# Kernel tuning notes

Hardware: AMD Instinct MI355X
Metric: run time of the kernel (lower is better)

Reference implementation:

```python
"""Hybrid diffusion / flow-matching backbone over latent tokens with an un-noised context prefix.

Inputs:
  x     (BATCH, SEQ, D_MODEL)     noisy latent tokens, flattened grid (row = t // GRID_W, col = t % GRID_W)
  c     (BATCH, D_MODEL)          per-sample conditioning vector (timestep + pooled condition)
  ctx   (BATCH, CTX_LEN, D_MODEL) context tokens (no grid, no position)
  c_ctx (D_MODEL,)                learned constant modulation vector for context tokens
  per-layer parameters stacked along a leading DEPTH axis.
Output: (BATCH, SEQ, D_MODEL) final-RMSNorm latent stream.

Per layer (shared by context and latent tokens):
  half-step SwiGLU  ->  parallel head groups [multi-head latent attention | bidirectional S5]
  ->  half-step SwiGLU; every sub-layer is pre-RMSNorm + adaLN shift/scale/gate.
Context tokens read only context tokens; latent tokens read all context and all latent tokens.
"""
import math
import jax, jax.numpy as jnp
from jax import lax

D_MODEL = 1024
BATCH = 8
SEQ = 4096
DEPTH = 1

GRID_W = 64
CTX_LEN = 256
N_MOD = 9
D_FF = 2816
MLA_HEADS = 12
QK_NOPE = 64
QK_ROPE = 32
V_HEAD = 64
Q_RANK = 256
KV_RANK = 128
MLA_WIDTH = MLA_HEADS * V_HEAD
SSM_GROUPS = 16
SSM_CH = 16
SSM_WIDTH = SSM_GROUPS * SSM_CH
SSM_STATE = 64
D_MIX = MLA_WIDTH + SSM_WIDTH
D_IN = Q_RANK + KV_RANK + QK_ROPE + SSM_WIDTH
ROPE_BASE = 10000.0
ATTN_SCALE = (QK_NOPE + QK_ROPE) ** -0.5
Q_BLOCK = 128
EPS = 1e-6
DT_MIN = 1e-3
DT_MAX = 1e-1


def rmsnorm(x, g):
    xf = x.astype(jnp.float32)
    y = xf * lax.rsqrt(jnp.mean(xf * xf, axis=-1, keepdims=True) + EPS)
    return (y * g.astype(jnp.float32)).astype(x.dtype)


def adaln(cvec, w_mod, b_mod):
    m = jax.nn.silu(cvec) @ w_mod + b_mod
    m = m.reshape(cvec.shape[0], 1, N_MOD, D_MODEL)
    return [m[:, :, i] for i in range(N_MOD)]


def modulate(x, g, shift, scale):
    return rmsnorm(x, g) * (1.0 + scale) + shift


def swiglu(h, w_gu, w_down):
    gate, up = jnp.split(h @ w_gu, 2, axis=-1)
    return (jax.nn.silu(gate) * up) @ w_down


def axial_rope_tables(n_tokens, dtype):
    rows = n_tokens // GRID_W
    row = jnp.repeat(jnp.arange(rows), GRID_W).astype(jnp.float32)
    col = jnp.tile(jnp.arange(GRID_W), rows).astype(jnp.float32)
    per_axis = QK_ROPE // 2
    inv_freq = ROPE_BASE ** (-jnp.arange(0, per_axis, 2, dtype=jnp.float32) / per_axis)
    ang = jnp.concatenate([row[:, None] * inv_freq, col[:, None] * inv_freq], axis=-1)
    return jnp.cos(ang).astype(dtype), jnp.sin(ang).astype(dtype)


def apply_rope(t, cos, sin):
    tp = t.reshape(t.shape[:-1] + (t.shape[-1] // 2, 2))
    t1, t2 = tp[..., 0], tp[..., 1]
    return jnp.stack([t1 * cos - t2 * sin, t1 * sin + t2 * cos], axis=-1).reshape(t.shape)


def project(h, w_in, g_cq, w_uq, g_ckv, w_ukv):
    bsz, n = h.shape[:2]
    p = h @ w_in
    c_q, c_kv, k_rope, u = jnp.split(p, [Q_RANK, Q_RANK + KV_RANK, Q_RANK + KV_RANK + QK_ROPE], axis=-1)
    q = (rmsnorm(c_q, g_cq) @ w_uq).reshape(bsz, n, MLA_HEADS, QK_NOPE + QK_ROPE)
    kv = (rmsnorm(c_kv, g_ckv) @ w_ukv).reshape(bsz, n, MLA_HEADS, QK_NOPE + V_HEAD)
    q_nope, q_rope = jnp.split(q, [QK_NOPE], axis=-1)
    k_nope, v = jnp.split(kv, [QK_NOPE], axis=-1)
    return q_nope, q_rope, k_nope, v, k_rope, u


def attend(q_nope, q_rope, k_nope, k_rope, v):
    s = (jnp.einsum('bqhd,bkhd->bhqk', q_nope, k_nope)
         + jnp.einsum('bqhr,bkr->bhqk', q_rope, k_rope)).astype(jnp.float32) * ATTN_SCALE
    p = jax.nn.softmax(s, axis=-1).astype(v.dtype)
    return jnp.einsum('bhqk,bkhd->bqhd', p, v)


def latent_attention(q_nope, q_rope, k_nope, k_rope, v):
    bsz, n = q_nope.shape[:2]
    nblk = n // Q_BLOCK

    def blocks(t):
        return t.reshape((bsz, nblk, Q_BLOCK) + t.shape[2:]).swapaxes(0, 1)

    o = lax.map(lambda q: attend(q[0], q[1], k_nope, k_rope, v), (blocks(q_nope), blocks(q_rope)))
    return o.swapaxes(0, 1).reshape(bsz, n, MLA_WIDTH)


def s5_discretize(lam_re, lam_im, log_dt, b_re, b_im):
    dt = jnp.exp(log_dt.astype(jnp.float32))[:, None]
    lr = jnp.minimum(lam_re.astype(jnp.float32), -1e-4)
    li = lam_im.astype(jnp.float32)
    mag = jnp.exp(lr * dt)
    ar, ai = mag * jnp.cos(li * dt), mag * jnp.sin(li * dt)
    den = lr * lr + li * li
    fr = ((ar - 1.0) * lr + ai * li) / den
    fi = (ai * lr - (ar - 1.0) * li) / den
    br, bi = b_re.astype(jnp.float32), b_im.astype(jnp.float32)
    bbr = fr[..., None] * br - fi[..., None] * bi
    bbi = fr[..., None] * bi + fi[..., None] * br
    return ar, ai, bbr, bbi


def complex_scan(ar, ai, br, bi, reverse):
    n = br.shape[1]
    a_r = jnp.broadcast_to(ar, (1, n) + ar.shape)
    a_i = jnp.broadcast_to(ai, (1, n) + ai.shape)

    def combine(e1, e2):
        a1r, a1i, b1r, b1i = e1
        a2r, a2i, b2r, b2i = e2
        return (a2r * a1r - a2i * a1i, a2r * a1i + a2i * a1r,
                a2r * b1r - a2i * b1i + b2r, a2r * b1i + a2i * b1r + b2i)

    return lax.associative_scan(combine, (a_r, a_i, br, bi), reverse=reverse, axis=1)


def s5_drive(u, bbr, bbi):
    return jnp.einsum('btgc,gpc->btgp', u, bbr), jnp.einsum('btgc,gpc->btgp', u, bbi)


def s5_readout(xr, xi, c_re, c_im):
    return (jnp.einsum('btgp,gcp->btgc', xr, c_re.astype(jnp.float32))
            - jnp.einsum('btgp,gcp->btgc', xi, c_im.astype(jnp.float32)))


def s5_glu(y, w_glu, dtype):
    bsz, n = y.shape[:2]
    z = jax.nn.gelu(y.reshape(bsz, n, SSM_WIDTH))
    a, g = jnp.split(z @ w_glu.astype(jnp.float32), 2, axis=-1)
    return (a * jax.nn.sigmoid(g)).astype(dtype)


def s5_branch(u_c, u_x, lam_re, lam_im, log_dt, b_re, b_im, c_re, c_im, d_skip, w_glu, with_ctx_out):
    bsz = u_x.shape[0]
    uc = u_c.reshape(bsz, u_c.shape[1], SSM_GROUPS, SSM_CH).astype(jnp.float32)
    ux = u_x.reshape(bsz, u_x.shape[1], SSM_GROUPS, SSM_CH).astype(jnp.float32)
    dsk = d_skip.reshape(SSM_GROUPS, SSM_CH).astype(jnp.float32)
    y_x = ux * dsk
    y_c = uc * dsk
    for d, rev in ((0, False), (1, True)):
        ar, ai, bbr, bbi = s5_discretize(lam_re[d], lam_im[d], log_dt[d], b_re[d], b_im[d])
        bcr, bci = s5_drive(uc, bbr, bbi)
        _, _, xcr, xci = complex_scan(ar, ai, bcr, bci, rev)
        end = 0 if rev else -1
        h0r, h0i = xcr[:, end][:, None], xci[:, end][:, None]
        bxr, bxi = s5_drive(ux, bbr, bbi)
        apr, api, xr, xi = complex_scan(ar, ai, bxr, bxi, rev)
        xr, xi = xr + apr * h0r - api * h0i, xi + apr * h0i + api * h0r
        y_x = y_x + s5_readout(xr, xi, c_re[d], c_im[d])
        if with_ctx_out:
            y_c = y_c + s5_readout(xcr, xci, c_re[d], c_im[d])
    out_x = s5_glu(y_x, w_glu, u_x.dtype)
    out_c = s5_glu(y_c, w_glu, u_c.dtype) if with_ctx_out else None
    return out_x, out_c


def hybrid_mixer(hx, hc, cos, sin, w_in, g_cq, w_uq, g_ckv, w_ukv, lam_re, lam_im, log_dt,
                 b_re, b_im, c_re, c_im, d_skip, w_glu, g_mla_out, g_ssm_out, w_out, with_ctx_out):
    bsz, n = hx.shape[:2]
    qn_x, qr_x, kn_x, v_x, kr_x, u_x = project(hx, w_in, g_cq, w_uq, g_ckv, w_ukv)
    qn_c, qr_c, kn_c, v_c, kr_c, u_c = project(hc, w_in, g_cq, w_uq, g_ckv, w_ukv)
    qr_x = apply_rope(qr_x, cos[:, None, :], sin[:, None, :])
    kr_x = apply_rope(kr_x, cos, sin)
    kn_all = jnp.concatenate([kn_c, kn_x], axis=1)
    kr_all = jnp.concatenate([kr_c, kr_x], axis=1)
    v_all = jnp.concatenate([v_c, v_x], axis=1)
    attn_x = latent_attention(qn_x, qr_x, kn_all, kr_all, v_all)
    ssm_x, ssm_c = s5_branch(u_c, u_x, lam_re, lam_im, log_dt, b_re, b_im, c_re, c_im,
                             d_skip, w_glu, with_ctx_out)
    out_x = jnp.concatenate([rmsnorm(attn_x, g_mla_out), rmsnorm(ssm_x, g_ssm_out)], axis=-1) @ w_out
    out_c = None
    if with_ctx_out:
        attn_c = attend(qn_c, qr_c, kn_c, kr_c, v_c).reshape(bsz, hc.shape[1], MLA_WIDTH)
        out_c = jnp.concatenate([rmsnorm(attn_c, g_mla_out), rmsnorm(ssm_c, g_ssm_out)], axis=-1) @ w_out
    return out_x, out_c


def setup_inputs(seed: int = 0) -> dict:
    key = jax.random.key(seed)
    ks = jax.random.split(key, 32)
    f32 = jnp.float32
    L = DEPTH

    def nrm(k, shape, s):
        return jax.random.normal(k, shape, f32) * s

    def gain(k, shape):
        return 1.0 + 0.01 * jax.random.normal(k, shape, f32)

    n_idx = jnp.arange(SSM_STATE, dtype=f32)
    ssm_shape = (L, 2, SSM_GROUPS, SSM_STATE)
    return {
        "x": nrm(ks[0], (BATCH, SEQ, D_MODEL), 1.0),
        "c": nrm(ks[1], (BATCH, D_MODEL), 1.0),
        "ctx": nrm(ks[2], (BATCH, CTX_LEN, D_MODEL), 1.0),
        "c_ctx": nrm(ks[3], (D_MODEL,), 1.0),
        "w_mod": nrm(ks[4], (L, D_MODEL, N_MOD * D_MODEL), 0.5 * D_MODEL ** -0.5),
        "b_mod": nrm(ks[5], (L, N_MOD * D_MODEL), 0.01),
        "g_ffn1": gain(ks[6], (L, D_MODEL)),
        "w_gu1": nrm(ks[7], (L, D_MODEL, 2 * D_FF), D_MODEL ** -0.5),
        "w_down1": nrm(ks[8], (L, D_FF, D_MODEL), D_FF ** -0.5),
        "g_mix": gain(ks[9], (L, D_MODEL)),
        "w_in": nrm(ks[10], (L, D_MODEL, D_IN), D_MODEL ** -0.5),
        "g_cq": gain(ks[11], (L, Q_RANK)),
        "w_uq": nrm(ks[12], (L, Q_RANK, MLA_HEADS * (QK_NOPE + QK_ROPE)), Q_RANK ** -0.5),
        "g_ckv": gain(ks[13], (L, KV_RANK)),
        "w_ukv": nrm(ks[14], (L, KV_RANK, MLA_HEADS * (QK_NOPE + V_HEAD)), KV_RANK ** -0.5),
        "lam_re": -0.5 + nrm(ks[15], ssm_shape, 0.01),
        "lam_im": math.pi * n_idx + nrm(ks[16], ssm_shape, 0.01),
        "log_dt": jax.random.uniform(ks[17], (L, 2, SSM_GROUPS), f32, math.log(DT_MIN), math.log(DT_MAX)),
        "b_re": nrm(ks[18], (L, 2, SSM_GROUPS, SSM_STATE, SSM_CH), (2 * SSM_CH) ** -0.5),
        "b_im": nrm(ks[19], (L, 2, SSM_GROUPS, SSM_STATE, SSM_CH), (2 * SSM_CH) ** -0.5),
        "c_re": nrm(ks[20], (L, 2, SSM_GROUPS, SSM_CH, SSM_STATE), SSM_STATE ** -0.5),
        "c_im": nrm(ks[21], (L, 2, SSM_GROUPS, SSM_CH, SSM_STATE), SSM_STATE ** -0.5),
        "d_skip": nrm(ks[22], (L, SSM_WIDTH), 1.0),
        "w_glu": nrm(ks[23], (L, SSM_WIDTH, 2 * SSM_WIDTH), SSM_WIDTH ** -0.5),
        "g_mla_out": gain(ks[24], (L, MLA_WIDTH)),
        "g_ssm_out": gain(ks[25], (L, SSM_WIDTH)),
        "w_out": nrm(ks[26], (L, D_MIX, D_MODEL), D_MIX ** -0.5),
        "g_ffn2": gain(ks[27], (L, D_MODEL)),
        "w_gu2": nrm(ks[28], (L, D_MODEL, 2 * D_FF), D_MODEL ** -0.5),
        "w_down2": nrm(ks[29], (L, D_FF, D_MODEL), D_FF ** -0.5),
        "g_final": gain(ks[30], (D_MODEL,)),
    }


def reference(x, c, ctx, c_ctx, w_mod, b_mod, g_ffn1, w_gu1, w_down1, g_mix, w_in, g_cq, w_uq,
              g_ckv, w_ukv, lam_re, lam_im, log_dt, b_re, b_im, c_re, c_im, d_skip, w_glu,
              g_mla_out, g_ssm_out, w_out, g_ffn2, w_gu2, w_down2, g_final):
    cos, sin = axial_rope_tables(x.shape[1], x.dtype)
    for l in range(DEPTH):
        last = l == DEPTH - 1
        mx = adaln(c, w_mod[l], b_mod[l])
        mc = adaln(c_ctx[None], w_mod[l], b_mod[l])
        x = x + 0.5 * mx[2] * swiglu(modulate(x, g_ffn1[l], mx[0], mx[1]), w_gu1[l], w_down1[l])
        ctx = ctx + 0.5 * mc[2] * swiglu(modulate(ctx, g_ffn1[l], mc[0], mc[1]), w_gu1[l], w_down1[l])
        hx = modulate(x, g_mix[l], mx[3], mx[4])
        hc = modulate(ctx, g_mix[l], mc[3], mc[4])
        mix_x, mix_c = hybrid_mixer(hx, hc, cos, sin, w_in[l], g_cq[l], w_uq[l], g_ckv[l], w_ukv[l],
                                    lam_re[l], lam_im[l], log_dt[l], b_re[l], b_im[l], c_re[l], c_im[l],
                                    d_skip[l], w_glu[l], g_mla_out[l], g_ssm_out[l], w_out[l],
                                    not last)
        x = x + mx[5] * mix_x
        x = x + 0.5 * mx[8] * swiglu(modulate(x, g_ffn2[l], mx[6], mx[7]), w_gu2[l], w_down2[l])
        if not last:
            ctx = ctx + mc[5] * mix_c
            ctx = ctx + 0.5 * mc[8] * swiglu(modulate(ctx, g_ffn2[l], mc[6], mc[7]), w_gu2[l], w_down2[l])
    return rmsnorm(x, g_final)
```

## Files before the change

### kernel.hip

```cpp
#include <hip/hip_runtime.h>
#include <hip/hip_cooperative_groups.h>
#include <cstdio>
#include <cstdint>
namespace cg = cooperative_groups;

#ifndef MK_ONE_LAUNCH
#define MK_ONE_LAUNCH 1
#endif

constexpr int DM = 1024, NB = 8, SEQ = 4096, CTXL = 256, NLAT = NB * SEQ, NCTX = NB * CTXL, MT = NLAT + NCTX;
constexpr int DFF = 2816, NMODV = 9 * DM;
constexpr int NH = 12, DQK = 96, DV = 64, SKV = CTXL + SEQ;
constexpr int DINP = 768;
constexpr float EPS = 1e-6f;
constexpr float QSCALE = 0.10206207261596577f * 1.4426950408889634f;
constexpr int SG = 16, SC = 16, SP = 64, CH = 64;
constexpr int AUR = 768, AUK = 1280;

__device__ __forceinline__ int tid_fresh() { int t = threadIdx.x; asm volatile("" : "+v"(t)); return t; }
namespace pg8 {
#define PG8_LAS __attribute__((address_space(3)))
typedef unsigned short bf16_t;
typedef short bf16x8 __attribute__((ext_vector_type(8)));
typedef float f32x4 __attribute__((ext_vector_type(4)));
typedef float f32x2 __attribute__((ext_vector_type(2)));
typedef unsigned u32x4 __attribute__((ext_vector_type(4)));
constexpr int BM = 256, BK = 64, HALF = 128, HTB = HALF * BK * 2, STAGE_BYTES = 8 * HTB, NXCD = 8, WGM = 8;
__host__ __device__ __forceinline__ int lds_byte(int r, int c) { const int st = (r >> 4) * 2 + (c >> 5), rr = r & 15, cc = c & 31, ob = rr * 64 + cc * 2; return st * 1024 + (ob ^ (((ob >> 9) & 1) << 5)); }
__host__ __device__ __forceinline__ void stage_rc(int b, int& R, int& C) { const int st = b / 1024, sb = b % 1024, swz = sb ^ (((sb >> 9) & 1) << 5); R = (st >> 1) * 16 + swz / 64; C = (st & 1) * 32 + (swz % 64) / 2; }
__host__ __device__ __forceinline__ int perm32(int rho) { const int n = rho >> 4, i = rho & 15; return 8 * (i >> 2) + 4 * n + (i & 3); }
struct Unit { int pm, pn; };
struct Gemm { const bf16_t* A; const bf16_t* Bt; int K, lda, ldb; };
struct StaticOrder {
    int nM, nN, nwg, G, c;
    __device__ void init(int M, int N, int G_, int c_) { nM = M / BM; nN = N / BM; nwg = nM * nN; G = G_; c = c_; }
    __device__ bool next(int i, Unit& u) const {
        const long L = (long)i * G + c; if (L >= nwg) return false;
        int wgid = (int)L; { const int q = nwg / NXCD, r = nwg % NXCD, xcd = wgid % NXCD, off = wgid / NXCD; wgid = (xcd < r ? xcd * (q + 1) : r * (q + 1) + (xcd - r) * q) + off; }
        const int nig = WGM * nN, gid = wgid / nig, fm = gid * WGM, gsz = (nM - fm) < WGM ? (nM - fm) : WGM;
        u.pm = fm + ((wgid % nig) % gsz); u.pn = (wgid % nig) / gsz; return true;
    }
};
struct OrderE { int G, c; __device__ bool next(int i, Unit& u) const { const int L = i * G + c; if (L >= SG * 3) return false; const int g = L / 3; u.pm = 3 * g + L % 3; u.pn = g; return true; } };
struct OrderY { int G, c; __device__ bool next(int i, Unit& u) const { const int L = i * G + c; if (L >= SG * 8) return false; const int g = L >> 3, r = L & 7; u.pm = 3 * g + (r >> 2); u.pn = 4 * g + (r & 3); return true; } };

__device__ __forceinline__ unsigned cvt_pk_bf16(float lo, float hi) { unsigned r; asm volatile("v_cvt_pk_bf16_f32 %0, %1, %2" : "=v"(r) : "v"(lo), "v"(hi)); return r; }

template <class Epi, class Sched, bool ALIGN_EPI>
__device__ __forceinline__ void gemm_phase(PG8_LAS unsigned char* lds, const Gemm g, const Sched& S, const Epi& E) {
    const int tid = tid_fresh(), wid = __builtin_amdgcn_readfirstlane(tid >> 6), lane = tid & 63, wr = wid >> 2, wc = wid & 3, fr = lane & 15, fq = lane >> 4;
    int K_ = g.K; asm volatile("" : "+s"(K_));
    const int K = K_, nt = K / BK;
    unsigned voffA[2], voffB[2];
#pragma unroll
    for (int i = 0; i < 2; ++i) { int R, C; stage_rc(tid * 16 + i * 8192, R, C); const int Rb = Epi::PERM ? ((R & ~31) + perm32(R & 31)) : R;
        voffA[i] = (unsigned)(R * g.lda + C) * 2u; voffB[i] = (unsigned)(Rb * g.ldb + C) * 2u; }
    const size_t kstep = (size_t)(BK * 2);
    const size_t hA = (size_t)HALF * g.lda * 2, hB = (size_t)HALF * g.ldb * 2, tA = 2 * hA, tB = 2 * hB;
    const unsigned ldsw = (unsigned)wid * 1024u;
    const int aoff = lds_byte(wr * 64 + fr, fq * 8), boff = lds_byte(wc * 32 + fr, fq * 8);
#define PG8_SA(b, h) (((b) * 2 + (h)) * HTB)
#define PG8_SB(b, h) ((4 + (b) * 2 + (h)) * HTB)
#define PG8_STAGE(bufoff, gbase, voff) do { _Pragma("unroll") for (int _i = 0; _i < 2; ++_i) \
        __builtin_amdgcn_global_load_lds((const unsigned*)((const char*)(gbase) + (voff)[_i]), (PG8_LAS unsigned*)(lds + (bufoff) + ldsw + _i * 8192), 16, 0, 0); } while (0)
#define PG8_LDA(dst, b, h) do { _Pragma("unroll") for (int m = 0; m < 4; ++m) _Pragma("unroll") for (int k = 0; k < 2; ++k) dst[m][k] = *(const PG8_LAS bf16x8*)(lds + PG8_SA(b, h) + aoff + m * 2048 + k * 1024); } while (0)
#define PG8_LDB(dst, b, h) do { _Pragma("unroll") for (int n = 0; n < 2; ++n) _Pragma("unroll") for (int k = 0; k < 2; ++k) dst[n][k] = *(const PG8_LAS bf16x8*)(lds + PG8_SB(b, h) + boff + n * 2048 + k * 1024); } while (0)
#define PG8_MMA(ai, bj, At, Bt) do { __builtin_amdgcn_s_setprio(1); _Pragma("unroll") for (int m = 0; m < 4; ++m) _Pragma("unroll") for (int n = 0; n < 2; ++n) _Pragma("unroll") for (int k = 0; k < 2; ++k) \
        acc[ai][bj][m][n] = __builtin_amdgcn_mfma_f32_16x16x32_bf16(Bt[n][k], At[m][k], acc[ai][bj][m][n], 0, 0, 0); __builtin_amdgcn_s_setprio(0); } while (0)
#define PG8_WAIT_V(n) asm volatile("s_waitcnt vmcnt(" #n ")" ::: "memory")
#define PG8_WAIT_L(n) asm volatile("s_waitcnt lgkmcnt(" #n ")" ::: "memory")
#define PG8_BAR __builtin_amdgcn_s_barrier()
#define PG8_SCHED __builtin_amdgcn_sched_barrier(0)
    Unit cur, nxt; int ui = 0;
    if (!S.next(0, cur)) return;
    f32x4 acc[2][2][4][2];
#pragma unroll
    for (int a = 0; a < 2; ++a)
#pragma unroll
        for (int b = 0; b < 2; ++b)
#pragma unroll
            for (int m = 0; m < 4; ++m)
#pragma unroll
                for (int n = 0; n < 2; ++n) acc[a][b][m][n] = (f32x4){0.f, 0.f, 0.f, 0.f};
    bf16x8 At[4][2], B0[2][2], B1[2][2];
    const char* cA = (const char*)g.A + (size_t)cur.pm * tA; const char* cB = (const char*)g.Bt + (size_t)cur.pn * tB;
    PG8_STAGE(PG8_SB(0, 0), cB, voffB); PG8_STAGE(PG8_SB(0, 1), cB + hB, voffB); PG8_STAGE(PG8_SA(0, 0), cA, voffA); PG8_STAGE(PG8_SA(0, 1), cA + hA, voffA);
    if (wr == 1) PG8_BAR;
    PG8_WAIT_V(2); PG8_BAR;
    PG8_STAGE(PG8_SB(1, 0), cB + kstep, voffB); PG8_STAGE(PG8_SA(1, 0), cA + kstep, voffA); PG8_STAGE(PG8_SB(1, 1), cB + hB + kstep, voffB);
    PG8_WAIT_V(6); PG8_BAR;
    for (;;) {
        const bool has_next = S.next(ui + 1, nxt);
        const char* nA = has_next ? (const char*)g.A + (size_t)nxt.pm * tA : cA; const char* nB = has_next ? (const char*)g.Bt + (size_t)nxt.pn * tB : cB;
        for (int t = 0; t < nt; t += 2) {
            const bool last = (t == nt - 2);
            const char* a1 = cA + (size_t)(t + 1) * kstep;
            const char* a2 = last ? nA : cA + (size_t)(t + 2) * kstep; const char* b2 = last ? nB : cB + (size_t)(t + 2) * kstep;
            const char* a3 = a2 + kstep; const char* b3 = b2 + kstep;
            PG8_LDB(B0, 0, 0); PG8_LDB(B1, 0, 1); PG8_SCHED; PG8_LDA(At, 0, 0); PG8_STAGE(PG8_SA(1, 1), a1 + hA, voffA);
            PG8_WAIT_V(8); PG8_WAIT_L(0); PG8_BAR; PG8_MMA(0, 0, At, B0); PG8_MMA(0, 1, At, B1); PG8_BAR; PG8_SCHED;
            PG8_LDA(At, 0, 1); PG8_STAGE(PG8_SB(0, 0), b2, voffB); PG8_STAGE(PG8_SB(0, 1), b2 + hB, voffB); PG8_STAGE(PG8_SA(0, 0), a2, voffA);
            PG8_WAIT_V(8); PG8_WAIT_L(0); PG8_BAR; PG8_MMA(1, 0, At, B0); PG8_MMA(1, 1, At, B1); PG8_BAR; PG8_SCHED;
            PG8_LDB(B0, 1, 0); PG8_LDB(B1, 1, 1); PG8_SCHED; PG8_LDA(At, 1, 0); PG8_STAGE(PG8_SA(0, 1), a2 + hA, voffA);
            PG8_WAIT_V(8); PG8_WAIT_L(0); PG8_BAR; PG8_MMA(0, 0, At, B0); PG8_MMA(0, 1, At, B1); PG8_BAR; PG8_SCHED;
            PG8_LDA(At, 1, 1); PG8_STAGE(PG8_SB(1, 0), b3, voffB); PG8_STAGE(PG8_SB(1, 1), b3 + hB, voffB); PG8_STAGE(PG8_SA(1, 0), a3, voffA);
            PG8_WAIT_V(8); PG8_WAIT_L(0); PG8_BAR; PG8_MMA(1, 0, At, B0); PG8_MMA(1, 1, At, B1); PG8_BAR; PG8_SCHED;
        }
        if constexpr (ALIGN_EPI) { if (wr == 0) PG8_BAR; }
        E(acc, cur, wr, wc, fr, fq);
        if (!has_next) break;
#pragma unroll
        for (int a = 0; a < 2; ++a)
#pragma unroll
            for (int b = 0; b < 2; ++b)
#pragma unroll
                for (int m = 0; m < 4; ++m)
#pragma unroll
                    for (int n = 0; n < 2; ++n) acc[a][b][m][n] = (f32x4){0.f, 0.f, 0.f, 0.f};
        cur = nxt; cA = nA; cB = nB; ++ui;
        if constexpr (ALIGN_EPI) { if (wr == 1) PG8_BAR; }
    }
    PG8_WAIT_V(0);
    if constexpr (!ALIGN_EPI) { if (wr == 0) PG8_BAR; }
    PG8_BAR;
#undef PG8_SA
#undef PG8_SB
#undef PG8_STAGE
#undef PG8_LDA
#undef PG8_LDB
#undef PG8_MMA
#undef PG8_WAIT_V
#undef PG8_WAIT_L
#undef PG8_BAR
#undef PG8_SCHED
}

__device__ __forceinline__ float sigmoidf_fast(float x) { return __builtin_amdgcn_rcpf(1.0f + __builtin_amdgcn_exp2f(-1.4426950408889634f * x)); }

struct EpiSwiGLU {
    static constexpr bool PERM = true;
    bf16_t* H; int ldh;
    __device__ __forceinline__ void operator()(const f32x4 (&acc)[2][2][4][2], const Unit& u, int wr, int wc, int fr, int fq) const {
        const int row0 = u.pm * BM + wr * 64 + fr, col0 = u.pn * HALF + wc * 32 + 8 * fq;
#pragma unroll
        for (int ai = 0; ai < 2; ++ai)
#pragma unroll
            for (int m = 0; m < 4; ++m) { bf16_t* rowp = H + (size_t)(row0 + ai * HALF + m * 16) * ldh + col0;
                float h[8];
#pragma unroll
                for (int n = 0; n < 2; ++n)
#pragma unroll
                    for (int j = 0; j < 4; ++j) { const float gt = acc[ai][0][m][n][j], up = acc[ai][1][m][n][j]; h[4 * n + j] = gt * sigmoidf_fast(gt) * up; }
                u32x4 w; w.x = cvt_pk_bf16(h[0], h[1]); w.y = cvt_pk_bf16(h[2], h[3]); w.z = cvt_pk_bf16(h[4], h[5]); w.w = cvt_pk_bf16(h[6], h[7]);
                *(u32x4*)rowp = w; }
    }
};
struct EpiResid {
    static constexpr bool PERM = false;
    const float* base; float* out; const float* cbase; float* cout; const float* gate; float coef;
    __device__ __forceinline__ void operator()(const f32x4 (&acc)[2][2][4][2], const Unit& u, int wr, int wc, int fr, int fq) const {
        const bool isc = u.pm >= NLAT / BM; const int mrow = isc ? NB : (u.pm >> 4);
        const float* bs = isc ? cbase - (size_t)NLAT * DM : base; float* os = isc ? cout - (size_t)NLAT * DM : out;
        const int row0 = u.pm * BM + wr * 64 + fr, col0 = u.pn * BM + wc * 32 + 4 * fq;
        f32x4 gv[2][2];
#pragma unroll
        for (int bj = 0; bj < 2; ++bj)
#pragma unroll
            for (int n = 0; n < 2; ++n) gv[bj][n] = *(const f32x4*)(gate + (size_t)mrow * NMODV + col0 + bj * HALF + n * 16) * coef;
#pragma unroll
        for (int ai = 0; ai < 2; ++ai)
#pragma unroll
            for (int m = 0; m < 4; ++m) { const size_t off = (size_t)(row0 + ai * HALF + m * 16) * DM + col0;
#pragma unroll
                for (int bj = 0; bj < 2; ++bj)
#pragma unroll
                    for (int n = 0; n < 2; ++n) { const f32x4 b = *(const f32x4*)(bs + off + bj * HALF + n * 16); *(f32x4*)(os + off + bj * HALF + n * 16) = b + gv[bj][n] * acc[ai][bj][m][n]; } }
    }
};
struct EpiF32 {
    static constexpr bool PERM = false;
    float* C; int ldc; int tile_cols;
    __device__ __forceinline__ void operator()(const f32x4 (&acc)[2][2][4][2], const Unit& u, int wr, int wc, int fr, int fq) const {
        const int row0 = u.pm * BM + wr * 64 + fr, col0 = (tile_cols ? 0 : u.pn * BM) + wc * 32 + 4 * fq;
#pragma unroll
        for (int ai = 0; ai < 2; ++ai)
#pragma unroll
            for (int m = 0; m < 4; ++m) { float* rowp = C + (size_t)(row0 + ai * HALF + m * 16) * ldc + col0;
#pragma unroll
                for (int bj = 0; bj < 2; ++bj)
#pragma unroll
                    for (int n = 0; n < 2; ++n) *(f32x4*)(rowp + bj * HALF + n * 16) = acc[ai][bj][m][n]; }
    }
};
struct EpiQ {
    static constexpr bool PERM = true;
    bf16_t* Q; const float* rope;
    __device__ __forceinline__ void operator()(const f32x4 (&acc)[2][2][4][2], const Unit& u, int wr, int wc, int fr, int fq) const {
        const int row0 = u.pm * BM + wr * 64 + fr, b = row0 >> 12, t0 = row0 & (SEQ - 1);
#pragma unroll
        for (int bj = 0; bj < 2; ++bj) { const int col8 = u.pn * BM + bj * HALF + wc * 32 + 8 * fq; if (col8 >= NH * DQK) continue;
            const int h = col8 / DQK, d = col8 - h * DQK; const bool rp = d >= 64;
            const unsigned qoff = (unsigned)((((b * NH + h) * SEQ + t0) * DQK + d) * 2);
            const unsigned roff = (unsigned)((t0 * 16 + (rp ? ((d - 64) >> 1) : 0)) * 8);
#pragma unroll
            for (int ai = 0; ai < 2; ++ai)
#pragma unroll
                for (int m = 0; m < 4; ++m) { const unsigned dr = (unsigned)(ai * HALF + m * 16);
                    float v[8];
#pragma unroll
                    for (int n = 0; n < 2; ++n)
#pragma unroll
                        for (int j = 0; j < 4; ++j) v[4 * n + j] = acc[ai][bj][m][n][j] * QSCALE;
                    if (rp) { const float* cs = (const float*)((const char*)rope + (roff + dr * 128u)); const f32x4 c0 = *(const f32x4*)cs, c1 = *(const f32x4*)(cs + 4);
                        const float cc[4] = {c0[0], c0[2], c1[0], c1[2]}, ss[4] = {c0[1], c0[3], c1[1], c1[3]};
#pragma unroll
                        for (int i = 0; i < 4; ++i) { const float t1 = v[2 * i], t2 = v[2 * i + 1]; v[2 * i] = t1 * cc[i] - t2 * ss[i]; v[2 * i + 1] = t1 * ss[i] + t2 * cc[i]; } }
                    u32x4 w; w.x = cvt_pk_bf16(v[0], v[1]); w.y = cvt_pk_bf16(v[2], v[3]); w.z = cvt_pk_bf16(v[4], v[5]); w.w = cvt_pk_bf16(v[6], v[7]);
                    *(u32x4*)((char*)Q + (qoff + dr * (unsigned)(DQK * 2))) = w; asm volatile("" ::: "memory"); } }
    }
};
struct EpiKV {
    static constexpr bool PERM = true;
    bf16_t* Kf; bf16_t* Vf;
    __device__ __forceinline__ void operator()(const f32x4 (&acc)[2][2][4][2], const Unit& u, int wr, int wc, int fr, int fq) const {
        const int row0 = u.pm * BM + wr * 64 + fr; const bool isc = u.pm >= NLAT / BM; int b, key0;
        if (isc) { const int r = row0 - NLAT; b = r >> 8; key0 = r & (CTXL - 1); } else { b = row0 >> 12; key0 = CTXL + (row0 & (SEQ - 1)); }
        const bool isk = wc < 2; const int d = (wc & 1) * 32 + 8 * fq;
        char* basep = isk ? (char*)Kf : (char*)Vf; const unsigned rs = isk ? (unsigned)(DQK * 2) : (unsigned)(DV * 2);
#pragma unroll
        for (int bj = 0; bj < 2; ++bj) { const int h = u.pn * 2 + bj;
            const unsigned off = (unsigned)((b * NH + h) * SKV + key0) * rs + (unsigned)(d * 2);
#pragma unroll
            for (int ai = 0; ai < 2; ++ai)
#pragma unroll
                for (int m = 0; m < 4; ++m) { const unsigned dr = (unsigned)(ai * HALF + m * 16);
                    const f32x4 v0 = acc[ai][bj][m][0], v1 = acc[ai][bj][m][1];
                    u32x4 w; w.x = cvt_pk_bf16(v0[0], v0[1]); w.y = cvt_pk_bf16(v0[2], v0[3]); w.z = cvt_pk_bf16(v1[0], v1[1]); w.w = cvt_pk_bf16(v1[2], v1[3]);
                    *(u32x4*)(basep + (off + dr * rs)) = w; asm volatile("" ::: "memory"); } }
    }
};
struct EpiY {
    static constexpr bool PERM = true;
    bf16_t* Zs;
    __device__ __forceinline__ void operator()(const f32x4 (&acc)[2][2][4][2], const Unit& u, int wr, int wc, int fr, int fq) const {
        const int g = u.pn >> 2, rl0 = (u.pm - 3 * g) * BM + wr * 64 + fr;
#pragma unroll
        for (int bj = 0; bj < 2; ++bj) { const int coll = (u.pn & 3) * BM + bj * HALF + wc * 32 + 8 * fq, t = coll >> 4, co8 = coll & 15;
#pragma unroll
            for (int ai = 0; ai < 2; ++ai)
#pragma unroll
                for (int m = 0; m < 4; ++m) { const int rl = rl0 + ai * HALF + m * 16, b = rl >> 6, k = rl & 63; const size_t tok = (size_t)b * SEQ + k * CH + t;
                    float z[8];
#pragma unroll
                    for (int n = 0; n < 2; ++n)
#pragma unroll
                        for (int j = 0; j < 4; ++j) { const float x = acc[ai][bj][m][n][j]; const float in = 1.5957691216057308f * (x + 0.044715f * x * x * x); z[4 * n + j] = x * sigmoidf_fast(in); }
                    u32x4 w; w.x = cvt_pk_bf16(z[0], z[1]); w.y = cvt_pk_bf16(z[2], z[3]); w.z = cvt_pk_bf16(z[4], z[5]); w.w = cvt_pk_bf16(z[6], z[7]);
                    *(u32x4*)(Zs + tok * 256 + g * 16 + co8) = w; } }
    }
};
struct EpiGLU {
    static constexpr bool PERM = true;
    bf16_t* O; int ldo; int coff;
    __device__ __forceinline__ void operator()(const f32x4 (&acc)[2][2][4][2], const Unit& u, int wr, int wc, int fr, int fq) const {
        const int row0 = u.pm * BM + wr * 64 + fr, col0 = coff + u.pn * HALF + wc * 32 + 8 * fq;
#pragma unroll
        for (int ai = 0; ai < 2; ++ai)
#pragma unroll
            for (int m = 0; m < 4; ++m) { bf16_t* rowp = O + (size_t)(row0 + ai * HALF + m * 16) * ldo + col0;
                float h[8];
#pragma unroll
                for (int n = 0; n < 2; ++n)
#pragma unroll
                    for (int j = 0; j < 4; ++j) h[4 * n + j] = acc[ai][0][m][n][j] * sigmoidf_fast(acc[ai][1][m][n][j]);
                u32x4 w; w.x = cvt_pk_bf16(h[0], h[1]); w.y = cvt_pk_bf16(h[2], h[3]); w.z = cvt_pk_bf16(h[4], h[5]); w.w = cvt_pk_bf16(h[6], h[7]);
                *(u32x4*)rowp = w; }
    }
};
}

namespace att {
using bf16x8 = __attribute__((ext_vector_type(8))) short;
using s16x4  = __attribute__((ext_vector_type(4))) short;
using f32x16 = __attribute__((ext_vector_type(16))) float;
using u32x4  = __attribute__((ext_vector_type(4))) unsigned;
constexpr int NW = 8, QBLK = 32, KVBLK = 64, NT = SKV / KVBLK;
constexpr int KROW = 208;
constexpr int SHM_K = KVBLK * KROW, SHM_V = KVBLK * DV * 2;
constexpr int OFF_V = 0, OFF_K = 2 * SHM_V, OFF_WS = OFF_K + 2 * SHM_K, OFF_OST = OFF_WS + NW * 64 * 4, LDS_BYTES = OFF_OST + NW * 4096;
constexpr float THRL = 8.0f;
#define SBAR() __builtin_amdgcn_sched_barrier(0)
__device__ __forceinline__ int crow(int r, int hi) { return (r & 3) + 8 * (r >> 2) + 4 * hi; }
__device__ __forceinline__ unsigned cvtpk(float lo, float hi) { unsigned r; asm volatile("v_cvt_pk_bf16_f32 %0, %1, %2" : "=v"(r) : "v"(lo), "v"(hi)); return r; }
__device__ __forceinline__ void partialSM(f32x16& p0, f32x16& p1, float& m_reg, float& alpha) {
  float pmax = p0[0];
#pragma unroll
  for (int r = 1; r < 16; ++r) pmax = fmaxf(pmax, p0[r]);
#pragma unroll
  for (int r = 0; r < 16; ++r) pmax = fmaxf(pmax, p1[r]);
  { auto rr = __builtin_amdgcn_permlane32_swap(__float_as_uint(pmax), __float_as_uint(pmax), false, false);
    pmax = fmaxf(__uint_as_float(rr[0]), __uint_as_float(rr[1])); }
  float mn;
  if (__builtin_expect(__all(pmax - m_reg <= THRL), 1)) { mn = m_reg; alpha = 1.f; }
  else { mn = fmaxf(m_reg, pmax); alpha = __builtin_amdgcn_exp2f(m_reg - mn); m_reg = mn; }
#pragma unroll
  for (int r = 0; r < 16; ++r) { p0[r] -= mn; p1[r] -= mn; }
#pragma unroll
  for (int r = 0; r < 16; ++r) p0[r] = __builtin_amdgcn_exp2f(p0[r]);
}
__device__ __forceinline__ void finishSM(f32x16& p0, f32x16& p1, float alpha, float& l_reg, bf16x8& pa0, bf16x8& pa1, bf16x8& pa2, bf16x8& pa3) {
#pragma unroll
  for (int r = 0; r < 16; ++r) p1[r] = __builtin_amdgcn_exp2f(p1[r]);
  float ps = 0;
#pragma unroll
  for (int r = 0; r < 16; ++r) ps += p0[r];
#pragma unroll
  for (int r = 0; r < 16; ++r) ps += p1[r];
  { auto rr = __builtin_amdgcn_permlane32_swap(__float_as_uint(ps), __float_as_uint(ps), false, false);
    ps = __uint_as_float(rr[0]) + __uint_as_float(rr[1]); }
  l_reg = l_reg * alpha + ps;
#define PK4(P, BASE, OUT) do { unsigned a0 = cvtpk(P[BASE + 0], P[BASE + 1]), a1 = cvtpk(P[BASE + 2], P[BASE + 3]);   \
    unsigned b0 = cvtpk(P[BASE + 4], P[BASE + 5]), b1 = cvtpk(P[BASE + 6], P[BASE + 7]);                              \
    auto r0 = __builtin_amdgcn_permlane32_swap(a0, b0, false, false); auto r1 = __builtin_amdgcn_permlane32_swap(a1, b1, false, false); \
    u32x4 w = {r0[0], r1[0], r0[1], r1[1]}; OUT = *reinterpret_cast<bf16x8*>(&w); } while (0)
  PK4(p0, 0, pa0); PK4(p0, 8, pa1); PK4(p1, 0, pa2); PK4(p1, 8, pa3);
#undef PK4
}
__device__ __forceinline__ void qkt(f32x16& p0, f32x16& p1, const char* Ks, const bf16x8* qr, int r32, int hi) {
  p0 = f32x16{}; p1 = f32x16{};
#pragma unroll
  for (int d0 = 0; d0 < 6; ++d0) { const int cb = (d0 * 16 + hi * 8) * 2;
    const bf16x8 b0 = *reinterpret_cast<const bf16x8*>(Ks + r32 * KROW + cb);
    const bf16x8 b1 = *reinterpret_cast<const bf16x8*>(Ks + (32 + r32) * KROW + cb);
    p0 = __builtin_amdgcn_mfma_f32_32x32x16_bf16(b0, qr[d0], p0, 0, 0, 0);
    p1 = __builtin_amdgcn_mfma_f32_32x32x16_bf16(b1, qr[d0], p1, 0, 0, 0); }
}
__device__ __forceinline__ int v_st(int k, int c) { const int kk = (k & ~0xC) | ((k & 4) << 1) | ((k & 8) >> 1); return ((kk >> 3) * 2 + (c >> 5)) * 512 + ((kk & 7) * 32 + (c & 31)) * 2; }
__device__ __forceinline__ int v_rd_base(int lane) { return ((lane & 3) << 3) | (((lane >> 2) & 3) << 6) | (((lane >> 4) & 1) << 5) | (((lane >> 5) & 1) << 8); }
constexpr int v_rd_off(int d0, int ks, int half) { return d0 * 512 + ks * 2048 + half * 1024; }
template <int OFF> __device__ __forceinline__ s16x4 tr_read(int vb) { s16x4 r; asm volatile("ds_read_b64_tr_b16 %0, %1 offset:%2" : "=&v"(r) : "v"(vb), "i"(OFF) : "memory"); return r; }
template <int D0> __device__ __forceinline__ void pv_one(f32x16& od, int vb, bf16x8 pa0, bf16x8 pa1, bf16x8 pa2, bf16x8 pa3) {
  const s16x4 l0 = tr_read<v_rd_off(D0, 0, 0)>(vb), h0 = tr_read<v_rd_off(D0, 0, 1)>(vb), l1 = tr_read<v_rd_off(D0, 1, 0)>(vb), h1 = tr_read<v_rd_off(D0, 1, 1)>(vb);
  const s16x4 l2 = tr_read<v_rd_off(D0, 2, 0)>(vb), h2 = tr_read<v_rd_off(D0, 2, 1)>(vb), l3 = tr_read<v_rd_off(D0, 3, 0)>(vb), h3 = tr_read<v_rd_off(D0, 3, 1)>(vb);
  asm volatile("s_waitcnt lgkmcnt(0)" ::: "memory"); SBAR();
#define PK(L, H) (bf16x8){L[0], L[1], L[2], L[3], H[0], H[1], H[2], H[3]}
  od = __builtin_amdgcn_mfma_f32_32x32x16_bf16(pa0, PK(l0, h0), od, 0, 0, 0);
  od = __builtin_amdgcn_mfma_f32_32x32x16_bf16(pa1, PK(l1, h1), od, 0, 0, 0);
  od = __builtin_amdgcn_mfma_f32_32x32x16_bf16(pa2, PK(l2, h2), od, 0, 0, 0);
  od = __builtin_amdgcn_mfma_f32_32x32x16_bf16(pa3, PK(l3, h3), od, 0, 0, 0);
#undef PK
}
__device__ __forceinline__ void pv_d0(f32x16* o, int vb, bf16x8 pa0, bf16x8 pa1, bf16x8 pa2, bf16x8 pa3) {
  pv_one<0>(o[0], vb, pa0, pa1, pa2, pa3); pv_one<1>(o[1], vb, pa0, pa1, pa2, pa3);
}
__device__ __forceinline__ void attn_unit(const unsigned short* __restrict__ Qb, const unsigned short* __restrict__ Kh, const unsigned short* __restrict__ Vh, unsigned short* __restrict__ Ob, int ldo, char* lds) {
  const int tid = tid_fresh(), wid = tid >> 6, lane = tid & 63, r32 = lane & 31, hi = lane >> 5;
  char* V_lds = lds + OFF_V; char* K_lds = lds + OFF_K;
  float* ws = (float*)(lds + OFF_WS) + wid * 64; float* li_l = ws; float* al_l = ws + 32;
  float m_reg = -1e30f, l_reg = 0; f32x16 o[2] = {}; bf16x8 qr[6];
  const unsigned short* Qw = Qb + (size_t)(wid * QBLK + r32) * DQK + hi * 8;
#pragma unroll
  for (int d0 = 0; d0 < 6; ++d0) qr[d0] = *reinterpret_cast<const bf16x8*>(Qw + d0 * 16);
  const bool k2 = wid < 4; const int c2 = k2 ? 512 + tid : tid;
  const int kst0 = (tid / 12) * KROW + (tid % 12) * 16, kst1 = (c2 / 12) * KROW + (c2 % 12) * 16, vst = v_st(tid >> 3, (tid & 7) * 8);
  const int vb0 = (int)(uintptr_t)V_lds + v_rd_base(lane);
  struct { bf16x8 k0, k1, v; } sr_[2];
#define SLOAD(i, key0) do { sr_[i].k0 = *reinterpret_cast<const bf16x8*>(Kh + (size_t)(key0) * DQK + tid * 8); sr_[i].k1 = *reinterpret_cast<const bf16x8*>(Kh + (size_t)(key0) * DQK + c2 * 8); \
    sr_[i].v = *reinterpret_cast<const bf16x8*>(Vh + (size_t)(key0) * DV + tid * 8); } while (0)
#define SWRITE(b, i) do { *(bf16x8*)(K_lds + (b) * SHM_K + kst0) = sr_[i].k0; if (k2) *(bf16x8*)(K_lds + (b) * SHM_K + kst1) = sr_[i].k1; *(bf16x8*)(V_lds + (b) * SHM_V + vst) = sr_[i].v; } while (0)
#define SWAIT() asm volatile("s_waitcnt vmcnt(3)" ::: "memory")
#define RESC(a) do { if (__any((a) < 1.f)) { if (hi == 0) al_l[r32] = (a); asm volatile("s_waitcnt lgkmcnt(0)" ::: "memory"); \
    _Pragma("unroll") for (int d = 0; d < 2; ++d) _Pragma("unroll") for (int r = 0; r < 16; ++r) o[d][r] *= al_l[crow(r, hi)]; } } while (0)
  f32x16 pA0, pA1, pB0, pB1; float alA, alB; bf16x8 pa0, pa1, pa2, pa3;
  SLOAD(0, 0); asm volatile("s_waitcnt vmcnt(0)" ::: "memory"); SWRITE(0, 0); __syncthreads();
  qkt(pA0, pA1, K_lds, qr, r32, hi); partialSM(pA0, pA1, m_reg, alA);
  SLOAD(1, KVBLK); SLOAD(0, 2 * KVBLK);
  SWAIT(); SWRITE(1, 1); __syncthreads();
  for (int j = 1; j + 1 < NT; j += 2) {
    SBAR(); qkt(pB0, pB1, K_lds + SHM_K, qr, r32, hi);
    finishSM(pA0, pA1, alA, l_reg, pa0, pa1, pa2, pa3); SBAR();
    SLOAD(1, (j + 2) * KVBLK); SBAR();
    pv_d0(o, vb0, pa0, pa1, pa2, pa3); partialSM(pB0, pB1, m_reg, alB);
    __syncthreads(); SWAIT(); SWRITE(0, 0);
    RESC(alB); __syncthreads();
    SBAR(); qkt(pA0, pA1, K_lds, qr, r32, hi);
    finishSM(pB0, pB1, alB, l_reg, pa0, pa1, pa2, pa3); SBAR();
    if (j + 3 < NT) SLOAD(0, (j + 3) * KVBLK); SBAR();
    pv_d0(o, vb0 + SHM_V, pa0, pa1, pa2, pa3); partialSM(pA0, pA1, m_reg, alA);
    __syncthreads(); SWAIT(); SWRITE(1, 1);
    RESC(alA); __syncthreads();
  }
  SBAR(); qkt(pB0, pB1, K_lds + SHM_K, qr, r32, hi);
  finishSM(pA0, pA1, alA, l_reg, pa0, pa1, pa2, pa3); SBAR();
  pv_d0(o, vb0, pa0, pa1, pa2, pa3); partialSM(pB0, pB1, m_reg, alB);
  __syncthreads(); RESC(alB);
  finishSM(pB0, pB1, alB, l_reg, pa0, pa1, pa2, pa3); SBAR();
  pv_d0(o, vb0 + SHM_V, pa0, pa1, pa2, pa3);
  if (hi == 0) li_l[r32] = l_reg; asm volatile("s_waitcnt lgkmcnt(0)" ::: "memory");
  float rli[16];
#pragma unroll
  for (int r = 0; r < 16; ++r) rli[r] = __builtin_amdgcn_rcpf(li_l[crow(r, hi)]);
  { unsigned short* stg = (unsigned short*)(lds + OFF_OST) + wid * 2048;
#pragma unroll
    for (int r = 0; r < 16; ++r) { const int orow = crow(r, hi);
#pragma unroll
      for (int d0 = 0; d0 < 2; ++d0) { const unsigned pk = cvtpk(o[d0][r] * rli[r], 0.f); stg[orow * 64 + d0 * 32 + r32] = (unsigned short)pk; } }
    asm volatile("s_waitcnt lgkmcnt(0)" ::: "memory");
    unsigned short* Ow = Ob + (size_t)(wid * QBLK) * ldo;
#pragma unroll
    for (int i = 0; i < 4; ++i) { const int row = i * 8 + (lane >> 3), ch = lane & 7; const u32x4 v = *(const u32x4*)(stg + row * 64 + ch * 8); *(u32x4*)(Ow + (size_t)row * ldo + ch * 8) = v; } }
  __syncthreads();
#undef SLOAD
#undef SWRITE
#undef SWAIT
#undef RESC
}
#undef SBAR
}

constexpr size_t al256(size_t x) { return (x + 255) / 256 * 256; }
constexpr size_t WS_CTL = 0, CTL_BYTES = 1u << 20;
constexpr size_t WS_MODS = WS_CTL + CTL_BYTES;
constexpr size_t WS_ROPE = WS_MODS + al256((size_t)9 * NMODV * 4);
constexpr size_t WS_KTAB = WS_ROPE + al256((size_t)SEQ * 16 * 2 * 4);
constexpr size_t WS_WGU1 = WS_KTAB + al256((size_t)SG * 2 * CH * 256 * 4);
constexpr size_t WS_WD1  = WS_WGU1 + al256((size_t)2 * DFF * DM * 2);
constexpr size_t WS_WGU2 = WS_WD1 + al256((size_t)DM * DFF * 2);
constexpr size_t WS_WD2  = WS_WGU2 + al256((size_t)2 * DFF * DM * 2);
constexpr size_t WS_WIN  = WS_WD2 + al256((size_t)DM * DFF * 2);
constexpr size_t WS_WUQ  = WS_WIN + al256((size_t)DINP * DM * 2);
constexpr size_t WS_WUKV = WS_WUQ + al256((size_t)1280 * 256 * 2);
constexpr size_t WS_WOUT = WS_WUKV + al256((size_t)1536 * 256 * 2);
constexpr size_t WS_WGLU = WS_WOUT + al256((size_t)DM * DM * 2);
constexpr size_t WS_BTY  = WS_WGLU + al256((size_t)512 * 256 * 2);
constexpr size_t WS_BTE  = WS_BTY + al256((size_t)SG * 1024 * AUK * 2);
constexpr size_t WS_AU   = WS_BTE + al256((size_t)SG * 256 * 1024 * 2);
constexpr size_t WS_E    = WS_AU + al256((size_t)SG * AUR * AUK * 2);
constexpr size_t WS_A    = WS_E + al256((size_t)SG * AUR * 256 * 4);
constexpr size_t WS_X1C  = WS_A + al256((size_t)MT * DM * 2);
constexpr size_t WS_CQ   = WS_X1C + al256((size_t)NCTX * DM * 4);
constexpr size_t WS_CKV  = WS_CQ + al256((size_t)NLAT * 256 * 2);
constexpr size_t WS_V    = WS_CKV + al256((size_t)MT * 256 * 2);
constexpr size_t WS_ZS   = WS_V + al256((size_t)NB * NH * SKV * DV * 2);
constexpr size_t WS_H    = WS_ZS + al256((size_t)NLAT * 256 * 2);
constexpr size_t WS_P    = WS_H;
constexpr size_t WS_Q    = WS_H;
constexpr size_t WS_K    = WS_P + al256((size_t)MT * DINP * 4);
constexpr size_t WS_END  = WS_H + al256((size_t)MT * DFF * 2);
static_assert(WS_K + (size_t)NB * NH * SKV * DQK * 2 <= WS_END && WS_P + (size_t)MT * DINP * 4 <= WS_END, "overlays fit in H");
static_assert(WS_END <= (size_t)512 * 1024 * 1024, "workspace map must fit 512 MiB");

#define LAS __attribute__((address_space(3)))
typedef unsigned short bf16;
typedef unsigned v4u __attribute__((ext_vector_type(4)));
typedef unsigned v2u __attribute__((ext_vector_type(2)));
typedef float f32x4 __attribute__((ext_vector_type(4)));
typedef float f32x2 __attribute__((ext_vector_type(2)));
#define LDS_WAIT() asm volatile("s_waitcnt lgkmcnt(0)" ::: "memory")
__device__ __forceinline__ unsigned f2bf(float f) { unsigned u = __builtin_bit_cast(unsigned, f); return (u + 0x7fffu + ((u >> 16) & 1u)) >> 16; }
__device__ __forceinline__ unsigned pk2(float lo, float hi) { return f2bf(lo) | (f2bf(hi) << 16); }
__device__ __forceinline__ float bf2f(unsigned short b) { return __builtin_bit_cast(float, (unsigned)b << 16); }
__device__ __forceinline__ float wave_sum(float v) {
#pragma unroll
    for (int o = 1; o < 64; o <<= 1) v += __shfl_xor(v, o);
    return v;
}

#define XB_TMO      128
#define XB_XCNT(j)  (256  + 64 * (j))
#define XB_XSUB(j)  (1280 + 64 * (j))
#define XB_XGEN(j)  (2304 + 64 * (j))
#define XB_TOP      3328
#define XB_TOPGEN   3392
#define XCD_BAR_WORDS 3456
#define XB_SPIN_CAP (1u << 22)
__device__ __forceinline__ unsigned xb_ld(unsigned* p)              { return __hip_atomic_load(p, __ATOMIC_RELAXED, __HIP_MEMORY_SCOPE_AGENT); }
__device__ __forceinline__ unsigned xb_add(unsigned* p, unsigned v) { return __hip_atomic_fetch_add(p, v, __ATOMIC_RELAXED, __HIP_MEMORY_SCOPE_AGENT); }
__device__ __forceinline__ unsigned xb_xcc_id() { return (unsigned)__builtin_amdgcn_s_getreg((3 << 11) | 20) & 0xFu; }
#define XB_SPIN(cond, bar) do { unsigned _sp = 0; while (cond) { __builtin_amdgcn_s_sleep(1); \
    if ((++_sp & 255u) == 0u) { if (xb_ld(&(bar)[XB_TMO])) break; if (_sp > XB_SPIN_CAP) { atomicAdd(&(bar)[XB_TMO], 1u); break; } } } } while (0)
struct XcdBarrier { unsigned* bar; unsigned x; volatile LAS unsigned* st; };
__device__ __forceinline__ XcdBarrier xcd_barrier_post(unsigned* bar, volatile LAS unsigned* st) {
    XcdBarrier b; b.bar = bar; b.x = xb_xcc_id(); b.st = st;
    if (threadIdx.x == 0) (void)xb_add(&bar[XB_XCNT(b.x)], 1u);
    return b;
}
__device__ __forceinline__ void xcd_barrier_complete(unsigned* bar, unsigned x, unsigned& nloc, unsigned& nx) {
    const unsigned G = gridDim.x * gridDim.y * gridDim.z;
    unsigned sum, cnt, mine, sp = 0u;
    for (;;) {
        sum = 0u; cnt = 0u; mine = 0u;
#pragma unroll
        for (unsigned j = 0; j < 16; ++j) { const unsigned c = xb_ld(&bar[XB_XCNT(j)]); sum += c; cnt += (c > 0u) ? 1u : 0u; mine = (j == x) ? c : mine; }
        if (sum == G) break;
        __builtin_amdgcn_s_sleep(1);
        if ((++sp & 255u) == 0u) { if (xb_ld(&bar[XB_TMO])) break; if (sp > XB_SPIN_CAP) { atomicAdd(&bar[XB_TMO], 1u); break; } }
    }
    nloc = mine > 0u ? mine : 1u; nx = cnt > 0u ? cnt : 1u;
}
__device__ __forceinline__ void xcd_barrier(const XcdBarrier& b) {
    asm volatile("s_waitcnt vmcnt(0)" ::: "memory");
    __syncthreads();
    if (threadIdx.x == 0) {
        unsigned* bar = b.bar;
        __builtin_amdgcn_s_waitcnt(0);
        unsigned nloc = b.st[0], nx = b.st[1];
        if (nloc == 0u) { xcd_barrier_complete(bar, b.x, nloc, nx); b.st[0] = nloc; b.st[1] = nx; }
        const unsigned old = xb_add(&bar[XB_XSUB(b.x)], 1u);
        const unsigned gen = old / nloc;
        if (old + 1u == (gen + 1u) * nloc) {
            __builtin_amdgcn_fence(__ATOMIC_RELEASE, "agent");
            asm volatile("s_waitcnt vmcnt(0)" ::: "memory");
            const unsigned og = xb_add(&bar[XB_TOP], 1u);
            const unsigned tg = og / nx;
            if (og + 1u == (tg + 1u) * nx) xb_add(&bar[XB_TOPGEN], 1u);
            else XB_SPIN(xb_ld(&bar[XB_TOPGEN]) == tg, bar);
            __builtin_amdgcn_fence(__ATOMIC_ACQUIRE, "agent");
            xb_add(&bar[XB_XGEN(b.x)], 1u);
            asm volatile("s_waitcnt vmcnt(0)" ::: "memory");
        } else {
            XB_SPIN(xb_ld(&bar[XB_XGEN(b.x)]) == gen, bar);
            __builtin_amdgcn_fence(__ATOMIC_ACQUIRE, "agent");
            asm volatile("s_waitcnt vmcnt(0)" ::: "memory");
        }
    }
    __syncthreads();
}

constexpr int NWAVES = 8, NTHREADS = 512, NPHASES = 17;
constexpr int RING_BYTES = 131072, LDSCTL_OFF = RING_BYTES, LDS_BYTES = 147456;
struct Args { const float* in[31]; float* out; unsigned char* ws; int ph_lo, ph_hi, use_bar, pad; };
enum { I_X = 0, I_C, I_CTX, I_CCTX, I_WMOD, I_BMOD, I_GFFN1, I_WGU1, I_WD1, I_GMIX, I_WIN, I_GCQ, I_WUQ, I_GCKV, I_WUKV, I_LAMRE, I_LAMIM, I_LOGDT, I_BRE, I_BIM, I_CRE, I_CIM,
       I_DSKIP, I_WGLU, I_GMLA, I_GSSM, I_WOUT, I_GFFN2, I_WGU2, I_WD2, I_GFINAL };

struct S5P { float lrdt, lidt_rev_hi; double lidt_rev; float fr, fi; };
__device__ __forceinline__ void s5_par(const float* lam_re, const float* lam_im, const float* log_dt, int d, int g, int p, float& lrdt, double& rev, float& fr, float& fi) {
    const float dt = __expf(log_dt[d * SG + g]); const float lr = fminf(lam_re[(d * SG + g) * SP + p], -1e-4f), li = lam_im[(d * SG + g) * SP + p];
    lrdt = lr * dt; rev = (double)li * (double)dt * 0.15915494309189535;
    double r1 = rev - __builtin_rint(rev); const float rf = (float)r1;
    const float mag = __expf(lrdt), ar = mag * __builtin_amdgcn_cosf(rf), ai = mag * __builtin_amdgcn_sinf(rf);
    const float den = lr * lr + li * li;
    fr = ((ar - 1.0f) * lr + ai * li) / den; fi = (ai * lr - (ar - 1.0f) * li) / den;
}
__device__ __forceinline__ void s5_apow(float lrdt, double rev, int e, float& wr, float& wi) {
    const float mag = __expf(lrdt * (float)e); double r = rev * (double)e; r -= __builtin_rint(r); const float rf = (float)r;
    wr = mag * __builtin_amdgcn_cosf(rf); wi = mag * __builtin_amdgcn_sinf(rf);
}

__device__ __forceinline__ void tr_item(const float* W, int N, int k0, int n0, bf16* WT, int ldt, int drow0, LAS float* scr, int lane) {
#pragma unroll 8
    for (int i = 0; i < 32; ++i) { const int kk = 2 * i + (lane >> 5); scr[kk * 33 + (lane & 31)] = W[(size_t)(k0 + kk) * N + n0 + (lane & 31)]; }
    LDS_WAIT(); asm volatile("" ::: "memory");
    const int c = lane & 7;
#pragma unroll
    for (int j = 0; j < 4; ++j) { const int n = (lane >> 3) + 8 * j; const LAS float* s = scr + (8 * c) * 33 + n;
        v4u o; o.x = pk2(s[0 * 33], s[1 * 33]); o.y = pk2(s[2 * 33], s[3 * 33]); o.z = pk2(s[4 * 33], s[5 * 33]); o.w = pk2(s[6 * 33], s[7 * 33]);
        *(v4u*)(WT + (size_t)(drow0 + n) * ldt + k0 + 8 * c) = o; }
    LDS_WAIT(); asm volatile("" ::: "memory");
}
__device__ __forceinline__ int glu_row(int n0, int Nh) { const int hh = n0 >= Nh ? 1 : 0, j = n0 - hh * Nh; return (j >> 7) * 256 + hh * 128 + (j & 127); }

typedef const __attribute__((address_space(4))) Args* ArgsP;
__device__ __forceinline__ ArgsP get_args() { ArgsP p = (ArgsP)__builtin_amdgcn_kernarg_segment_ptr(); asm volatile("" : "+s"(p)); return p; }
template <int ph> __device__ __forceinline__ void run_phase(unsigned char* lds_raw) {
    ArgsP ap = get_args();
    LAS unsigned char* lds = (LAS unsigned char*)lds_raw;
    const int tid = tid_fresh(), lane = tid & 63, wave = __builtin_amdgcn_readfirstlane(tid >> 6);
    const int G = gridDim.x, bx = blockIdx.x, vcu = (G % 8 == 0) ? (bx % 8) * (G / 8) + bx / 8 : bx;
    const int gw = vcu * NWAVES + wave, NGW = G * NWAVES;
    unsigned char* ws = ap->ws;
    float* MODS = (float*)(ws + WS_MODS); float* ROPE = (float*)(ws + WS_ROPE); float* KTAB = (float*)(ws + WS_KTAB);
    bf16* WGU1 = (bf16*)(ws + WS_WGU1); bf16* WD1 = (bf16*)(ws + WS_WD1); bf16* WGU2 = (bf16*)(ws + WS_WGU2); bf16* WD2 = (bf16*)(ws + WS_WD2);
    bf16* WIN = (bf16*)(ws + WS_WIN); bf16* WUQ = (bf16*)(ws + WS_WUQ); bf16* WUKV = (bf16*)(ws + WS_WUKV); bf16* WOUT = (bf16*)(ws + WS_WOUT); bf16* WGLU = (bf16*)(ws + WS_WGLU);
    bf16* BTY = (bf16*)(ws + WS_BTY); bf16* BTE = (bf16*)(ws + WS_BTE); bf16* AU = (bf16*)(ws + WS_AU); float* EB = (float*)(ws + WS_E);
    bf16* A = (bf16*)(ws + WS_A); float* X1C = (float*)(ws + WS_X1C); bf16* CQ = (bf16*)(ws + WS_CQ); bf16* CKV = (bf16*)(ws + WS_CKV);
    bf16* VF = (bf16*)(ws + WS_V); bf16* ZS = (bf16*)(ws + WS_ZS); bf16* H = (bf16*)(ws + WS_H); float* P = (float*)(ws + WS_P); bf16* QF = (bf16*)(ws + WS_Q); bf16* KF = (bf16*)(ws + WS_K);
    float* X1 = ap->out;

        if constexpr (ph == 0) {
            LAS float* fl = (LAS float*)lds;
            {
                LAS float* sil = fl;
                LAS float* red = fl + 9 * 1024;
                for (int i = tid; i < 9 * 1024; i += NTHREADS) { const int r = i >> 10, k = i & 1023; const float c = r < NB ? ap->in[I_C][r * DM + k] : ap->in[I_CCTX][k]; sil[i] = c * pg8::sigmoidf_fast(c); }
                __syncthreads();
                const int cgp = tid & 7, kg = tid >> 3;
                for (int item = bx; item < NMODV / 32; item += G) {
                    const int j0 = item * 32 + cgp * 4;
                    f32x4 acc[9];
#pragma unroll
                    for (int r = 0; r < 9; ++r) acc[r] = (f32x4){0.f, 0.f, 0.f, 0.f};
#pragma unroll 4
                    for (int kk = 0; kk < 16; ++kk) { const int k = kg * 16 + kk; const f32x4 w = *(const f32x4*)(ap->in[I_WMOD] + (size_t)k * NMODV + j0);
#pragma unroll
                        for (int r = 0; r < 9; ++r) acc[r] += w * sil[r * 1024 + k]; }
#pragma unroll
                    for (int r = 0; r < 9; ++r) *(LAS f32x4*)(red + (kg * 9 + r) * 32 + cgp * 4) = acc[r];
                    __syncthreads();
                    if (tid < 9 * 32) { const int r = tid >> 5, c = tid & 31; float s = 0.f;
                        for (int q = 0; q < 64; ++q) s += red[(q * 9 + r) * 32 + c];
                        MODS[(size_t)r * NMODV + item * 32 + c] = s + ap->in[I_BMOD][item * 32 + c]; }
                    __syncthreads();
                }
            }
            {
                LAS float* Cr = fl; LAS float* Ci = fl + 1024; LAS float* Br = fl + 2048; LAS float* Bi = fl + 3072; LAS float* Wr = fl + 4096; LAS float* Wi = fl + 4160;
                for (int item = bx; item < 2 * SG * 8; item += G) {
                    const int d = item >> 7, g = (item >> 3) & 15, oct = item & 7;
                    __syncthreads();
                    for (int i = tid; i < 1024; i += NTHREADS) {
                        Cr[i] = ap->in[I_CRE][(size_t)(d * SG + g) * 1024 + i]; Ci[i] = ap->in[I_CIM][(size_t)(d * SG + g) * 1024 + i];
                        const int p = i >> 4; float lrdt, fr, fi; double rev; s5_par(ap->in[I_LAMRE], ap->in[I_LAMIM], ap->in[I_LOGDT], d, g, p, lrdt, rev, fr, fi);
                        const float br = ap->in[I_BRE][(size_t)(d * SG + g) * 1024 + i], bi = ap->in[I_BIM][(size_t)(d * SG + g) * 1024 + i];
                        Br[i] = fr * br - fi * bi; Bi[i] = fr * bi + fi * br; }
                    for (int tt = 0; tt < 8; ++tt) { const int tau = oct * 8 + tt;
                        __syncthreads();
                        if (tid < SP) { float lrdt, fr, fi; double rev; s5_par(ap->in[I_LAMRE], ap->in[I_LAMIM], ap->in[I_LOGDT], d, g, tid, lrdt, rev, fr, fi); float wr, wi; s5_apow(lrdt, rev, tau, wr, wi); Wr[tid] = wr; Wi[tid] = wi; }
                        __syncthreads();
                        if (tid < 256) { const int co = tid >> 4, ci = tid & 15; float s = 0.f;
                            for (int p = 0; p < SP; ++p) { const float cr = Cr[co * 64 + p], cim = Ci[co * 64 + p], wr = Wr[p], wi = Wi[p];
                                const float cwr = cr * wr - cim * wi, cwi = cr * wi + cim * wr; s += cwr * Br[p * 16 + ci] - cwi * Bi[p * 16 + ci]; }
                            KTAB[((size_t)(g * 2 + d) * CH + tau) * 256 + tid] = s; }
                    }
                }
                __syncthreads();
            }
            LAS float* scr = (LAS float*)(lds + wave * 16384);
            {
                const int I1 = (DM / 64) * (2 * DFF / 32), I2 = (DFF / 64) * (DM / 32), I3 = (DM / 64) * (672 / 32), I4 = (256 / 64) * (1152 / 32), I5 = (128 / 64) * (1536 / 32), I6 = (DM / 64) * (DM / 32), I7 = (256 / 64) * (512 / 32);
                const int NIT = 2 * I1 + 2 * I2 + I3 + I4 + I5 + I6 + I7;
                for (int it = gw; it < NIT; it += NGW) {
                    int r = it;
                    if (r < 2 * I1) { const int which = r >= I1; r -= which * I1; const int nblk = 2 * DFF / 32, kb = r / nblk, nb = r % nblk;
                        tr_item(ap->in[which ? I_WGU2 : I_WGU1], 2 * DFF, kb * 64, nb * 32, which ? WGU2 : WGU1, DM, glu_row(nb * 32, DFF) - 0, scr, lane); continue; } r -= 2 * I1;
                    if (r < 2 * I2) { const int which = r >= I2; r -= which * I2; const int nblk = DM / 32, kb = r / nblk, nb = r % nblk;
                        tr_item(ap->in[which ? I_WD2 : I_WD1], DM, kb * 64, nb * 32, which ? WD2 : WD1, DFF, nb * 32, scr, lane); continue; } r -= 2 * I2;
                    if (r < I3) { const int nblk = 672 / 32, kb = r / nblk, nb = r % nblk; tr_item(ap->in[I_WIN], 672, kb * 64, nb * 32, WIN, DM, nb * 32, scr, lane); continue; } r -= I3;
                    if (r < I4) { const int nblk = 1152 / 32, kb = r / nblk, nb = r % nblk; tr_item(ap->in[I_WUQ], 1152, kb * 64, nb * 32, WUQ, 256, nb * 32, scr, lane); continue; } r -= I4;
                    if (r < I5) { const int nblk = 1536 / 32, kb = r / nblk, nb = r % nblk; tr_item(ap->in[I_WUKV], 1536, kb * 64, nb * 32, WUKV, 256, nb * 32, scr, lane); continue; } r -= I5;
                    if (r < I6) { const int nblk = DM / 32, kb = r / nblk, nb = r % nblk; tr_item(ap->in[I_WOUT], DM, kb * 64, nb * 32, WOUT, DM, nb * 32, scr, lane); continue; } r -= I6;
                    { const int nblk = 512 / 32, kb = r / nblk, nb = r % nblk; tr_item(ap->in[I_WGLU], 512, kb * 64, nb * 32, WGLU, 256, glu_row(nb * 32, 256), scr, lane); }
                }
            }
            { const v4u z = {0u, 0u, 0u, 0u}; const int gt = vcu * NTHREADS + tid, NGT = G * NTHREADS;
              for (int i = gt; i < 96 * DM / 8; i += NGT) *(v4u*)(WIN + (size_t)672 * DM + (size_t)i * 8) = z;
              for (int i = gt; i < 128 * 256 / 8; i += NGT) *(v4u*)(WUQ + (size_t)1152 * 256 + (size_t)i * 8) = z;
              for (int i = gt; i < 1536 * 16; i += NGT) *(v4u*)(WUKV + (size_t)(i >> 4) * 256 + 128 + (i & 15) * 8) = z;
              for (int i = gt; i < SEQ * 16; i += NGT) { const int t = i >> 4, ii = i & 15; const float pos = (float)(ii < 8 ? (t >> 6) : (t & 63));
                  const float invf = exp2f(-(float)(ii & 7) * (13.287712379549449f / 8.0f)); const float ang = pos * invf;
                  double rv = (double)ang * 0.15915494309189535; rv -= __builtin_rint(rv); const float rf = (float)rv;
                  *(f32x2*)(ROPE + (size_t)i * 2) = (f32x2){__builtin_amdgcn_cosf(rf), __builtin_amdgcn_sinf(rf)}; }
            }
            for (int it = gw; it < SG * 2 * CH; it += NGW) { const int g = it >> 7, d = (it >> 6) & 1, t = it & 63, p = lane;
                float lrdt, fr, fi; double rev; s5_par(ap->in[I_LAMRE], ap->in[I_LAMIM], ap->in[I_LOGDT], d, g, p, lrdt, rev, fr, fi);
                float wr, wi; s5_apow(lrdt, rev, d == 0 ? t + 1 : CH - t, wr, wi);
#pragma unroll 4
                for (int co = 0; co < SC; ++co) { const float cr = ap->in[I_CRE][((size_t)(d * SG + g) * SC + co) * SP + p], cim = ap->in[I_CIM][((size_t)(d * SG + g) * SC + co) * SP + p];
                    const float re = cr * wr - cim * wi, im = cr * wi + cim * wr;
                    *(unsigned*)(BTY + ((size_t)g * 1024 + t * 16 + co) * AUK + 1024 + d * 128 + 2 * p) = pk2(re, -im); } }
            for (int it = gw; it < SG * 2 * SP; it += NGW) { const int g = it >> 7, d = (it >> 6) & 1, p = it & 63, s = lane;
                float lrdt, fr, fi; double rev; s5_par(ap->in[I_LAMRE], ap->in[I_LAMIM], ap->in[I_LOGDT], d, g, p, lrdt, rev, fr, fi);
                float wr, wi; s5_apow(lrdt, rev, d == 0 ? CH - 1 - s : s, wr, wi);
                float ore[16], oim[16];
#pragma unroll
                for (int ci = 0; ci < SC; ++ci) { const float br = ap->in[I_BRE][((size_t)(d * SG + g) * SP + p) * SC + ci], bi = ap->in[I_BIM][((size_t)(d * SG + g) * SP + p) * SC + ci];
                    const float bbr = fr * br - fi * bi, bbi = fr * bi + fi * br; ore[ci] = wr * bbr - wi * bbi; oim[ci] = wr * bbi + wi * bbr; }
                bf16* r0 = BTE + ((size_t)g * 256 + d * 128 + 2 * p) * 1024 + s * 16; bf16* r1 = r0 + 1024;
                v4u a, b2; a.x = pk2(ore[0], ore[1]); a.y = pk2(ore[2], ore[3]); a.z = pk2(ore[4], ore[5]); a.w = pk2(ore[6], ore[7]); b2.x = pk2(ore[8], ore[9]); b2.y = pk2(ore[10], ore[11]); b2.z = pk2(ore[12], ore[13]); b2.w = pk2(ore[14], ore[15]);
                *(v4u*)r0 = a; *(v4u*)(r0 + 8) = b2;
                a.x = pk2(oim[0], oim[1]); a.y = pk2(oim[2], oim[3]); a.z = pk2(oim[4], oim[5]); a.w = pk2(oim[6], oim[7]); b2.x = pk2(oim[8], oim[9]); b2.y = pk2(oim[10], oim[11]); b2.z = pk2(oim[12], oim[13]); b2.w = pk2(oim[14], oim[15]);
                *(v4u*)r1 = a; *(v4u*)(r1 + 8) = b2; }
        }
        if constexpr (ph == 1 || ph == 4 || ph == 13) {
            const int gi = ph == 1 ? I_GFFN1 : ph == 4 ? I_GMIX : I_GFFN2, msh = ph == 1 ? 0 : ph == 4 ? 3 : 6;
            const float* gvec = ap->in[gi];
            const int nrows = ph == 13 ? NLAT : MT;
            for (int r = gw; r < nrows; r += NGW) {
                const bool isc = r >= NLAT; const int mrow = isc ? NB : (r >> 12);
                const float* src = ph == 1 ? (isc ? ap->in[I_CTX] + (size_t)(r - NLAT) * DM : ap->in[I_X] + (size_t)r * DM) : (isc ? X1C + (size_t)(r - NLAT) * DM : X1 + (size_t)r * DM);
                const float* shift = MODS + (size_t)mrow * NMODV + msh * DM; const float* scale = shift + DM;
                f32x4 v[4]; float s = 0.f;
#pragma unroll
                for (int j = 0; j < 4; ++j) { v[j] = *(const f32x4*)(src + 4 * lane + 256 * j); s += (v[j].x * v[j].x + v[j].y * v[j].y) + (v[j].z * v[j].z + v[j].w * v[j].w); }
                const float rinv = 1.0f / sqrtf(wave_sum(s) * (1.0f / DM) + EPS);
#pragma unroll
                for (int j = 0; j < 4; ++j) { const int c = 4 * lane + 256 * j; const f32x4 gg = *(const f32x4*)(gvec + c), sc = *(const f32x4*)(scale + c), sh = *(const f32x4*)(shift + c);
                    const f32x4 y = v[j] * rinv * gg * (sc + 1.0f) + sh; v2u o; o.x = pk2(y.x, y.y); o.y = pk2(y.z, y.w); *(v2u*)(A + (size_t)r * DM + c) = o; }
            }
            if (ph == 1) {
                for (int it = gw; it < SG * CH * SC; it += NGW) { const int g = it >> 10, t = (it >> 4) & 63, co = it & 15, s = lane;
                    float v[16];
#pragma unroll
                    for (int ci = 0; ci < 16; ++ci) v[ci] = 0.f;
                    if (s <= t) { const float* k0 = KTAB + ((size_t)(g * 2 + 0) * CH + (t - s)) * 256 + co * 16;
#pragma unroll
                        for (int q = 0; q < 4; ++q) { const f32x4 x = *(const f32x4*)(k0 + 4 * q); v[4 * q] += x.x; v[4 * q + 1] += x.y; v[4 * q + 2] += x.z; v[4 * q + 3] += x.w; } }
                    if (s >= t) { const float* k1 = KTAB + ((size_t)(g * 2 + 1) * CH + (s - t)) * 256 + co * 16;
#pragma unroll
                        for (int q = 0; q < 4; ++q) { const f32x4 x = *(const f32x4*)(k1 + 4 * q); v[4 * q] += x.x; v[4 * q + 1] += x.y; v[4 * q + 2] += x.z; v[4 * q + 3] += x.w; } }
                    if (s == t) { const float dsk = ap->in[I_DSKIP][g * 16 + co];
#pragma unroll
                        for (int ci = 0; ci < 16; ++ci) v[ci] += (ci == co) ? dsk : 0.f; }
                    bf16* dst = BTY + ((size_t)g * 1024 + t * 16 + co) * AUK + s * 16;
                    v4u a, b2; a.x = pk2(v[0], v[1]); a.y = pk2(v[2], v[3]); a.z = pk2(v[4], v[5]); a.w = pk2(v[6], v[7]); b2.x = pk2(v[8], v[9]); b2.y = pk2(v[10], v[11]); b2.z = pk2(v[12], v[13]); b2.w = pk2(v[14], v[15]);
                    *(v4u*)dst = a; *(v4u*)(dst + 8) = b2; }
            }
        }
        if constexpr (ph == 2 || ph == 14) {
            const int M = ph == 2 ? MT : NLAT;
            pg8::Gemm g{A, ph == 2 ? WGU1 : WGU2, DM, DM, DM}; pg8::StaticOrder S; S.init(M, 2 * DFF, G, bx);
            pg8::EpiSwiGLU E{H, DFF};
            pg8::gemm_phase<pg8::EpiSwiGLU, pg8::StaticOrder, true>(lds, g, S, E);
        }
        if constexpr (ph == 3 || ph == 12 || ph == 15) {
            const int M = ph == 3 ? MT : NLAT;
            pg8::Gemm g{ph == 12 ? A : H, ph == 3 ? WD1 : ph == 12 ? WOUT : WD2, ph == 12 ? DM : DFF, ph == 12 ? DM : DFF, ph == 12 ? DM : DFF};
            pg8::StaticOrder S; S.init(M, DM, G, bx);
            pg8::EpiResid E{ph == 3 ? ap->in[I_X] : X1, X1, ap->in[I_CTX], X1C, MODS + (ph == 3 ? 2 : ph == 12 ? 5 : 8) * DM, ph == 12 ? 1.0f : 0.5f};
            pg8::gemm_phase<pg8::EpiResid, pg8::StaticOrder, true>(lds, g, S, E);
        }
        if constexpr (ph == 5) {
            pg8::Gemm g{A, WIN, DM, DM, DM}; pg8::StaticOrder S; S.init(MT, DINP, G, bx);
            pg8::EpiF32 E{P, DINP, 0};
            pg8::gemm_phase<pg8::EpiF32, pg8::StaticOrder, true>(lds, g, S, E);
        }
        if constexpr (ph == 6) {
            for (int r = gw; r < MT; r += NGW) {
                const float* pr = P + (size_t)r * DINP; const bool isc = r >= NLAT;
                int b, t, key; if (isc) { const int q = r - NLAT; b = q >> 8; t = q & 255; key = t; } else { b = r >> 12; t = r & (SEQ - 1); key = CTXL + t; }
                if (!isc) { const f32x4 v = *(const f32x4*)(pr + 4 * lane); const float s = wave_sum((v.x * v.x + v.y * v.y) + (v.z * v.z + v.w * v.w));
                    const float rinv = 1.0f / sqrtf(s * (1.0f / 256.0f) + EPS); const f32x4 gq = *(const f32x4*)(ap->in[I_GCQ] + 4 * lane); const f32x4 y = v * rinv * gq;
                    v2u o; o.x = pk2(y.x, y.y); o.y = pk2(y.z, y.w); *(v2u*)(CQ + (size_t)r * 256 + 4 * lane) = o; }
                { const f32x2 v = *(const f32x2*)(pr + 256 + 2 * lane); const float s = wave_sum(v.x * v.x + v.y * v.y); const float rinv = 1.0f / sqrtf(s * (1.0f / 128.0f) + EPS);
                  const f32x2 gk = *(const f32x2*)(ap->in[I_GCKV] + 2 * lane); *(unsigned*)(CKV + (size_t)r * 256 + 2 * lane) = pk2(v.x * rinv * gk.x, v.y * rinv * gk.y);
                  *(unsigned*)(CKV + (size_t)r * 256 + 128 + 2 * lane) = 0u; }
                { const int i = lane & 15; const f32x2 v = *(const f32x2*)(pr + 384 + 2 * i); float o1 = v.x, o2 = v.y;
                  if (!isc) { const f32x2 cs = *(const f32x2*)(ROPE + ((size_t)t * 16 + i) * 2); o1 = v.x * cs.x - v.y * cs.y; o2 = v.x * cs.y + v.y * cs.x; }
                  const unsigned w = pk2(o1, o2);
#pragma unroll
                  for (int j = 0; j < 3; ++j) { const int h = (lane >> 4) + 4 * j; *(unsigned*)(KF + ((size_t)(b * NH + h) * SKV + key) * DQK + 64 + 2 * i) = w; } }
                { const f32x4 v = *(const f32x4*)(pr + 416 + 4 * lane); const int g = lane >> 2, ci0 = (lane & 3) * 4;
                  const int rowl = isc ? 512 + b * 4 + (t >> 6) : b * 64 + (t >> 6); const int s = t & 63;
                  v2u o; o.x = pk2(v.x, v.y); o.y = pk2(v.z, v.w); *(v2u*)(AU + ((size_t)g * AUR + rowl) * AUK + s * 16 + ci0) = o; }
            }
        }
        if constexpr (ph == 7) {
            { pg8::Gemm g{CQ, WUQ, 256, 256, 256}; pg8::StaticOrder S; S.init(NLAT, 1280, G, bx); pg8::EpiQ E{QF, ROPE};
              pg8::gemm_phase<pg8::EpiQ, pg8::StaticOrder, true>(lds, g, S, E); }
            { pg8::Gemm g{CKV, WUKV, 256, 256, 256}; pg8::StaticOrder S; S.init(MT, 1536, G, bx); pg8::EpiKV E{KF, VF};
              pg8::gemm_phase<pg8::EpiKV, pg8::StaticOrder, true>(lds, g, S, E); }
            { pg8::Gemm g{AU, BTE, 1024, AUK, 1024}; pg8::OrderE S{G, bx}; pg8::EpiF32 E{EB, 256, 1};
              pg8::gemm_phase<pg8::EpiF32, pg8::OrderE, true>(lds, g, S, E); }
        }
        if constexpr (ph == 8) {
            { const int ci = vcu * NTHREADS + tid;
              if (ci < NB * SG * 2 * SP) { const int p = ci & 63, d = (ci >> 6) & 1, g = (ci >> 7) & 15, b = ci >> 11;
                float lrdt, fr, fi; double rev; s5_par(ap->in[I_LAMRE], ap->in[I_LAMIM], ap->in[I_LOGDT], d, g, p, lrdt, rev, fr, fi);
                float ar, ai; s5_apow(lrdt, rev, CH, ar, ai);
                const float* Eg = EB + (size_t)g * AUR * 256 + d * 128 + 2 * p; bf16* Xg = AU + (size_t)g * AUR * AUK + 1024 + d * 128 + 2 * p;
                float xr = 0.f, xi = 0.f;
                for (int kc = 0; kc < 4; ++kc) { const int c = d == 0 ? kc : 3 - kc; const f32x2 e = *(const f32x2*)(Eg + (size_t)(512 + b * 4 + c) * 256);
                    const float nr = ar * xr - ai * xi + e.x, ni = ar * xi + ai * xr + e.y; xr = nr; xi = ni; }
#pragma unroll 8
                for (int k = 0; k < 64; ++k) { const int c = d == 0 ? k : 63 - k; const f32x2 e = *(const f32x2*)(Eg + (size_t)(b * 64 + c) * 256);
                    *(unsigned*)(Xg + (size_t)(b * 64 + c) * AUK) = pk2(xr, xi);
                    const float nr = ar * xr - ai * xi + e.x, ni = ar * xi + ai * xr + e.y; xr = nr; xi = ni; }
              } }
            for (int i = 0; ; ++i) { const int u = i * G + vcu; if (u >= NB * NH * (SEQ / 256)) break; const int bh = u >> 4, qb = u & 15, b = bh / NH, h = bh - b * NH;
                att::attn_unit(QF + ((size_t)bh * SEQ + qb * 256) * DQK, KF + (size_t)bh * SKV * DQK, VF + (size_t)bh * SKV * DV, A + ((size_t)b * SEQ + qb * 256) * DM + h * DV, DM, (char*)lds_raw); }
        }
        if constexpr (ph == 9) {
            pg8::Gemm g{AU, BTY, AUK, AUK, AUK}; pg8::OrderY S{G, bx}; pg8::EpiY E{ZS};
            pg8::gemm_phase<pg8::EpiY, pg8::OrderY, true>(lds, g, S, E);
        }
        if constexpr (ph == 10) {
            pg8::Gemm g{ZS, WGLU, 256, 256, 256}; pg8::StaticOrder S; S.init(NLAT, 512, G, bx); pg8::EpiGLU E{A, DM, 768};
            pg8::gemm_phase<pg8::EpiGLU, pg8::StaticOrder, true>(lds, g, S, E);
        }
        if constexpr (ph == 11) {
            for (int r = gw; r < NLAT; r += NGW) {
                bf16* row = A + (size_t)r * DM + 16 * lane; v4u w0 = *(const v4u*)row, w1 = *(const v4u*)(row + 8);
                float x[16]; const unsigned ww[8] = {w0.x, w0.y, w0.z, w0.w, w1.x, w1.y, w1.z, w1.w};
#pragma unroll
                for (int q = 0; q < 8; ++q) { x[2 * q] = __builtin_bit_cast(float, ww[q] << 16); x[2 * q + 1] = __builtin_bit_cast(float, ww[q] & 0xffff0000u); }
                float s = 0.f;
#pragma unroll
                for (int q = 0; q < 16; ++q) s += x[q] * x[q];
                const bool isa = lane < 48; const float sa = wave_sum(isa ? s : 0.f), ss = wave_sum(isa ? 0.f : s);
                const float rinv = isa ? 1.0f / sqrtf(sa * (1.0f / 768.0f) + EPS) : 1.0f / sqrtf(ss * (1.0f / 256.0f) + EPS);
                const float* gp = isa ? ap->in[I_GMLA] + 16 * lane : ap->in[I_GSSM] + 16 * (lane - 48);
                unsigned o[8];
#pragma unroll
                for (int q = 0; q < 4; ++q) { const f32x4 gg = *(const f32x4*)(gp + 4 * q); o[2 * q] = pk2(x[4 * q] * rinv * gg.x, x[4 * q + 1] * rinv * gg.y); o[2 * q + 1] = pk2(x[4 * q + 2] * rinv * gg.z, x[4 * q + 3] * rinv * gg.w); }
                *(v4u*)row = (v4u){o[0], o[1], o[2], o[3]}; *(v4u*)(row + 8) = (v4u){o[4], o[5], o[6], o[7]};
            }
        }
        if constexpr (ph == 16) {
            const float* gvec = ap->in[I_GFINAL];
            for (int r = gw; r < NLAT; r += NGW) {
                float* src = X1 + (size_t)r * DM; f32x4 v[4]; float s = 0.f;
#pragma unroll
                for (int j = 0; j < 4; ++j) { v[j] = *(const f32x4*)(src + 4 * lane + 256 * j); s += (v[j].x * v[j].x + v[j].y * v[j].y) + (v[j].z * v[j].z + v[j].w * v[j].w); }
                const float rinv = 1.0f / sqrtf(wave_sum(s) * (1.0f / DM) + EPS);
#pragma unroll
                for (int j = 0; j < 4; ++j) { const int c = 4 * lane + 256 * j; const f32x4 gg = *(const f32x4*)(gvec + c); *(f32x4*)(src + c) = v[j] * rinv * gg; }
            }
        }
}


template <int ph> __global__ void __launch_bounds__(NTHREADS, 2) fwd_ph(Args args) {
    extern __shared__ __attribute__((aligned(16))) unsigned char lds_raw[];
    run_phase<ph>(lds_raw);
}
#if MK_ONE_LAUNCH
__global__ void __launch_bounds__(NTHREADS, 2) fwd_all(Args args) {
    extern __shared__ __attribute__((aligned(16))) unsigned char lds_raw[];
    LAS unsigned char* lds = (LAS unsigned char*)lds_raw;
    const int tid = threadIdx.x;
    for (int u = tid; u < (LDS_BYTES - LDSCTL_OFF) / 4; u += NTHREADS) ((LAS unsigned*)(lds + LDSCTL_OFF))[u] = 0u;
    __syncthreads();
    XcdBarrier bar = xcd_barrier_post((unsigned*)(get_args()->ws + WS_CTL) + 4096, (volatile LAS unsigned*)(lds + LDSCTL_OFF + 64));
    run_phase<0>(lds_raw); cg::this_grid().sync();
    run_phase<1>(lds_raw); xcd_barrier(bar);
    run_phase<2>(lds_raw); xcd_barrier(bar);
    run_phase<3>(lds_raw); xcd_barrier(bar);
    run_phase<4>(lds_raw); xcd_barrier(bar);
    run_phase<5>(lds_raw); xcd_barrier(bar);
    run_phase<6>(lds_raw); xcd_barrier(bar);
    run_phase<7>(lds_raw); xcd_barrier(bar);
    run_phase<8>(lds_raw); xcd_barrier(bar);
    run_phase<9>(lds_raw); xcd_barrier(bar);
    run_phase<10>(lds_raw); xcd_barrier(bar);
    run_phase<11>(lds_raw); xcd_barrier(bar);
    run_phase<12>(lds_raw); xcd_barrier(bar);
    run_phase<13>(lds_raw); xcd_barrier(bar);
    run_phase<14>(lds_raw); xcd_barrier(bar);
    run_phase<15>(lds_raw); xcd_barrier(bar);
    run_phase<16>(lds_raw);
}
#endif

#include <utility>
#if MK_ONE_LAUNCH
#define KFUNC ((const void*)fwd_all)
static bool set_lds_attr() { return hipFuncSetAttribute((const void*)fwd_all, hipFuncAttributeMaxDynamicSharedMemorySize, LDS_BYTES) == hipSuccess; }
#else
#define KFUNC ((const void*)fwd_ph<2>)
template <int... P> static bool set_lds_attr_seq(std::integer_sequence<int, P...>) { bool ok = true; ((ok = ok && hipFuncSetAttribute((const void*)fwd_ph<P>, hipFuncAttributeMaxDynamicSharedMemorySize, LDS_BYTES) == hipSuccess), ...); return ok; }
static bool set_lds_attr() { return set_lds_attr_seq(std::make_integer_sequence<int, NPHASES>{}); }
template <int P> static void launch_one(const Args& a, int grid, hipStream_t stream) { fwd_ph<P><<<dim3(grid), dim3(NTHREADS), LDS_BYTES, stream>>>(a); }
template <int... P> static void launch_all_phases(const Args& a, int grid, hipStream_t stream, std::integer_sequence<int, P...>) { (launch_one<P>(a, grid, stream), ...); }
#endif
extern "C" void kernel_launch(void* const* d_in, const int* in_sizes, int n_in, void* d_out, int out_size, void* d_ws, size_t ws_size, hipStream_t stream) {
    static int grid = 0;
    if (grid == 0) {
        if (n_in != 31 || out_size != NLAT * DM || ws_size < WS_END) { fprintf(stderr, "kernel_launch: unexpected shapes n_in %d out %d ws %zu (need %zu)\n", n_in, out_size, ws_size, (size_t)WS_END); grid = -1; return; }
        int dev = 0, cus = 0, per_cu = 0;
        if (hipGetDevice(&dev) != hipSuccess || hipDeviceGetAttribute(&cus, hipDeviceAttributeMultiprocessorCount, dev) != hipSuccess) { grid = -1; return; }
        if (!set_lds_attr()) { fprintf(stderr, "kernel_launch: hipFuncSetAttribute failed\n"); grid = -1; return; }
        if (hipOccupancyMaxActiveBlocksPerMultiprocessor(&per_cu, KFUNC, NTHREADS, LDS_BYTES) != hipSuccess || per_cu < 1) { fprintf(stderr, "kernel_launch: occupancy query says %d\n", per_cu); per_cu = 1; }
        (void)hipGetLastError();
        grid = cus;
    }
    if (grid < 0) return;
    (void)hipMemsetAsync((char*)d_ws + WS_CTL, 0, CTL_BYTES, stream);
    Args a{};
    for (int i = 0; i < 31; ++i) a.in[i] = (const float*)d_in[i];
    a.out = (float*)d_out; a.ws = (unsigned char*)d_ws;
#if MK_ONE_LAUNCH
    a.ph_lo = 0; a.ph_hi = NPHASES; a.use_bar = 1;
    void* kargs[] = {&a};
    hipError_t e = hipLaunchCooperativeKernel((const void*)fwd_all, dim3(grid), dim3(NTHREADS), kargs, LDS_BYTES, stream);
    if (e != hipSuccess) fprintf(stderr, "kernel_launch: cooperative launch failed: %s (grid %d)\n", hipGetErrorString(e), grid);
#else
    a.ph_lo = 0; a.ph_hi = 1; a.use_bar = 0;
    launch_all_phases(a, grid, stream, std::make_integer_sequence<int, NPHASES>{});
    const hipError_t le = hipPeekAtLastError();
    if (le != hipSuccess) fprintf(stderr, "kernel_launch: launch failed: %s\n", hipGetErrorName(le));
#endif
}
```

Baseline: 2.684 ms.

## Fold mix/ffn2 RMSNorm modulation into residual and GEMM epilogues, drop norm phases

Removes the standalone RMSNorm+modulate phases 4 and 13. The residual GEMM epilogue now writes the gated bf16 input for the next GEMM and per-tile partial sums of squares, and the downstream GEMM epilogues apply the row rsqrt scale plus a precomputed shift·W bias. It also folds the attention running-max subtraction into the QK^T MFMA accumulator init, and adds a PROBE_DUP debug hook that is off by default. The saving is two full memory passes over the activations plus two grid barriers, at the cost of extra epilogue work. It also changes numerics, since the norm is now applied after the bf16 GEMM rather than before it.

Result: faster. 2.623 ms (-2.3%).

```diff
diff --git a/kernel.hip b/kernel.hip
--- a/kernel.hip
+++ b/kernel.hip
@@ -6,6 +6,9 @@
 
 #ifndef MK_ONE_LAUNCH
 #define MK_ONE_LAUNCH 1
+#endif
+#ifndef PROBE_DUP
+#define PROBE_DUP -1
 #endif
 
 constexpr int DM = 1024, NB = 8, SEQ = 4096, CTXL = 256, NLAT = NB * SEQ, NCTX = NB * CTXL, MT = NLAT + NCTX;
@@ -137,59 +140,85 @@
 
 __device__ __forceinline__ float sigmoidf_fast(float x) { return __builtin_amdgcn_rcpf(1.0f + __builtin_amdgcn_exp2f(-1.4426950408889634f * x)); }
 
-struct EpiSwiGLU {
+template <bool MOD> struct EpiSwiGLU {
     static constexpr bool PERM = true;
-    bf16_t* H; int ldh;
+    bf16_t* H; int ldh; const float* RS; const float* SHW;
     __device__ __forceinline__ void operator()(const f32x4 (&acc)[2][2][4][2], const Unit& u, int wr, int wc, int fr, int fq) const {
-        const int row0 = u.pm * BM + wr * 64 + fr, col0 = u.pn * HALF + wc * 32 + 8 * fq;
+        const int row0 = u.pm * BM + wr * 64 + fr, c0 = wc * 32 + 8 * fq, col0 = u.pn * HALF + c0; const int mrow = u.pm >= NLAT / BM ? NB : (u.pm >> 4);
+        f32x4 sg[2], su[2];
+        if (MOD) {
+#pragma unroll
+            for (int n = 0; n < 2; ++n) { sg[n] = *(const f32x4*)(SHW + (size_t)mrow * (2 * DFF) + u.pn * BM + c0 + 4 * n); su[n] = *(const f32x4*)(SHW + (size_t)mrow * (2 * DFF) + u.pn * BM + HALF + c0 + 4 * n); } }
 #pragma unroll
         for (int ai = 0; ai < 2; ++ai)
 #pragma unroll
-            for (int m = 0; m < 4; ++m) { bf16_t* rowp = H + (size_t)(row0 + ai * HALF + m * 16) * ldh + col0;
+            for (int m = 0; m < 4; ++m) { const int row = row0 + ai * HALF + m * 16; bf16_t* rowp = H + (size_t)row * ldh + col0;
+                float rinv = 1.f; if (MOD) { const f32x4 q = *(const f32x4*)(RS + (size_t)row * 4); rinv = 1.0f / sqrtf(((q[0] + q[1]) + (q[2] + q[3])) * (1.0f / DM) + EPS); }
                 float h[8];
 #pragma unroll
                 for (int n = 0; n < 2; ++n)
 #pragma unroll
-                    for (int j = 0; j < 4; ++j) { const float gt = acc[ai][0][m][n][j], up = acc[ai][1][m][n][j]; h[4 * n + j] = gt * sigmoidf_fast(gt) * up; }
+                    for (int j = 0; j < 4; ++j) { float gt = acc[ai][0][m][n][j], up = acc[ai][1][m][n][j]; if (MOD) { gt = gt * rinv + sg[n][j]; up = up * rinv + su[n][j]; } h[4 * n + j] = gt * sigmoidf_fast(gt) * up; }
                 u32x4 w; w.x = cvt_pk_bf16(h[0], h[1]); w.y = cvt_pk_bf16(h[2], h[3]); w.z = cvt_pk_bf16(h[4], h[5]); w.w = cvt_pk_bf16(h[6], h[7]);
                 *(u32x4*)rowp = w; }
     }
 };
-struct EpiResid {
-    static constexpr bool PERM = false;
-    const float* base; float* out; const float* cbase; float* cout; const float* gate; float coef;
+template <bool MOD> struct EpiResid {
+    static constexpr bool PERM = true;
+    const float* base; float* out; const float* cbase; float* cout; const float* gate;
+    const float* gvec; const float* scale; bf16_t* A2; float* RS; float coef;
     __device__ __forceinline__ void operator()(const f32x4 (&acc)[2][2][4][2], const Unit& u, int wr, int wc, int fr, int fq) const {
         const bool isc = u.pm >= NLAT / BM; const int mrow = isc ? NB : (u.pm >> 4);
         const float* bs = isc ? cbase - (size_t)NLAT * DM : base; float* os = isc ? cout - (size_t)NLAT * DM : out;
-        const int row0 = u.pm * BM + wr * 64 + fr, col0 = u.pn * BM + wc * 32 + 4 * fq;
-        f32x4 gv[2][2];
+        const int row0 = u.pm * BM + wr * 64 + fr, col0 = u.pn * BM + wc * 32 + 8 * fq;
+        PG8_LAS float* part = (PG8_LAS float*)(unsigned)(STAGE_BYTES + 1024);
+        f32x4 gv[2][2], G[2][2];
 #pragma unroll
         for (int bj = 0; bj < 2; ++bj)
 #pragma unroll
-            for (int n = 0; n < 2; ++n) gv[bj][n] = *(const f32x4*)(gate + (size_t)mrow * NMODV + col0 + bj * HALF + n * 16) * coef;
+            for (int n = 0; n < 2; ++n) { gv[bj][n] = *(const f32x4*)(gate + (size_t)mrow * NMODV + col0 + bj * HALF + n * 4) * coef;
+                if (MOD) G[bj][n] = *(const f32x4*)(gvec + col0 + bj * HALF + n * 4) * (*(const f32x4*)(scale + (size_t)mrow * NMODV + col0 + bj * HALF + n * 4) + 1.0f); }
 #pragma unroll
         for (int ai = 0; ai < 2; ++ai)
 #pragma unroll
-            for (int m = 0; m < 4; ++m) { const size_t off = (size_t)(row0 + ai * HALF + m * 16) * DM + col0;
+            for (int m = 0; m < 4; ++m) { const size_t off = (size_t)(row0 + ai * HALF + m * 16) * DM + col0; float ss = 0.f;
+#pragma unroll
+                for (int bj = 0; bj < 2; ++bj) {
+                    const f32x4 x0 = *(const f32x4*)(bs + off + bj * HALF) + gv[bj][0] * acc[ai][bj][m][0], x1 = *(const f32x4*)(bs + off + bj * HALF + 4) + gv[bj][1] * acc[ai][bj][m][1];
+                    *(f32x4*)(os + off + bj * HALF) = x0; *(f32x4*)(os + off + bj * HALF + 4) = x1;
+                    if (MOD) { ss += (x0[0] * x0[0] + x0[1] * x0[1]) + (x0[2] * x0[2] + x0[3] * x0[3]) + (x1[0] * x1[0] + x1[1] * x1[1]) + (x1[2] * x1[2] + x1[3] * x1[3]);
+                        const f32x4 a0 = x0 * G[bj][0], a1 = x1 * G[bj][1];
+                        u32x4 w; w.x = cvt_pk_bf16(a0[0], a0[1]); w.y = cvt_pk_bf16(a0[2], a0[3]); w.z = cvt_pk_bf16(a1[0], a1[1]); w.w = cvt_pk_bf16(a1[2], a1[3]);
+                        *(u32x4*)(A2 + off + bj * HALF) = w; } }
+                if (MOD) { ss += __shfl_xor(ss, 16); ss += __shfl_xor(ss, 32); if (fq == 0) part[wc * BM + ai * HALF + wr * 64 + m * 16 + fr] = ss; }
+                if (m & 1) asm volatile("" ::: "memory"); }
+        if (MOD) {
+            asm volatile("s_waitcnt lgkmcnt(0)\n\ts_barrier" ::: "memory");
+            const int tid = (wr * 4 + wc) * 64 + fq * 16 + fr;
+            if (tid < BM) RS[(size_t)(u.pm * BM + tid) * 4 + u.pn] = (part[tid] + part[BM + tid]) + (part[2 * BM + tid] + part[3 * BM + tid]);
+        }
+    }
+};
+template <bool MOD> struct EpiF32 {
+    static constexpr bool PERM = false;
+    float* C; int ldc; int tile_cols; const float* RS; const float* SHW;
+    __device__ __forceinline__ void operator()(const f32x4 (&acc)[2][2][4][2], const Unit& u, int wr, int wc, int fr, int fq) const {
+        const int row0 = u.pm * BM + wr * 64 + fr, col0 = (tile_cols ? 0 : u.pn * BM) + wc * 32 + 4 * fq; const int mrow = u.pm >= NLAT / BM ? NB : (u.pm >> 4);
+        f32x4 sh[2][2];
+        if (MOD) {
+#pragma unroll
+            for (int bj = 0; bj < 2; ++bj)
+#pragma unroll
+                for (int n = 0; n < 2; ++n) sh[bj][n] = *(const f32x4*)(SHW + (size_t)mrow * ldc + col0 + bj * HALF + n * 16); }
+#pragma unroll
+        for (int ai = 0; ai < 2; ++ai)
+#pragma unroll
+            for (int m = 0; m < 4; ++m) { const int row = row0 + ai * HALF + m * 16; float* rowp = C + (size_t)row * ldc + col0;
+                float rinv = 1.f; if (MOD) { const f32x4 q = *(const f32x4*)(RS + (size_t)row * 4); rinv = 1.0f / sqrtf(((q[0] + q[1]) + (q[2] + q[3])) * (1.0f / DM) + EPS); }
 #pragma unroll
                 for (int bj = 0; bj < 2; ++bj)
 #pragma unroll
-                    for (int n = 0; n < 2; ++n) { const f32x4 b = *(const f32x4*)(bs + off + bj * HALF + n * 16); *(f32x4*)(os + off + bj * HALF + n * 16) = b + gv[bj][n] * acc[ai][bj][m][n]; } }
-    }
-};
-struct EpiF32 {
-    static constexpr bool PERM = false;
-    float* C; int ldc; int tile_cols;
-    __device__ __forceinline__ void operator()(const f32x4 (&acc)[2][2][4][2], const Unit& u, int wr, int wc, int fr, int fq) const {
-        const int row0 = u.pm * BM + wr * 64 + fr, col0 = (tile_cols ? 0 : u.pn * BM) + wc * 32 + 4 * fq;
-#pragma unroll
-        for (int ai = 0; ai < 2; ++ai)
-#pragma unroll
-            for (int m = 0; m < 4; ++m) { float* rowp = C + (size_t)(row0 + ai * HALF + m * 16) * ldc + col0;
-#pragma unroll
-                for (int bj = 0; bj < 2; ++bj)
-#pragma unroll
-                    for (int n = 0; n < 2; ++n) *(f32x4*)(rowp + bj * HALF + n * 16) = acc[ai][bj][m][n]; }
+                    for (int n = 0; n < 2; ++n) { f32x4 v = acc[ai][bj][m][n]; if (MOD) v = v * rinv + sh[bj][n]; *(f32x4*)(rowp + bj * HALF + n * 16) = v; } }
     }
 };
 struct EpiQ {
@@ -292,7 +321,7 @@
 #define SBAR() __builtin_amdgcn_sched_barrier(0)
 __device__ __forceinline__ int crow(int r, int hi) { return (r & 3) + 8 * (r >> 2) + 4 * hi; }
 __device__ __forceinline__ unsigned cvtpk(float lo, float hi) { unsigned r; asm volatile("v_cvt_pk_bf16_f32 %0, %1, %2" : "=v"(r) : "v"(lo), "v"(hi)); return r; }
-__device__ __forceinline__ void partialSM(f32x16& p0, f32x16& p1, float& m_reg, float& alpha) {
+template <bool FIRST> __device__ __forceinline__ void partialSM(f32x16& p0, f32x16& p1, float& m_reg, f32x16& negm, float& alpha) {
   float pmax = p0[0];
 #pragma unroll
   for (int r = 1; r < 16; ++r) pmax = fmaxf(pmax, p0[r]);
@@ -300,11 +329,13 @@
   for (int r = 0; r < 16; ++r) pmax = fmaxf(pmax, p1[r]);
   { auto rr = __builtin_amdgcn_permlane32_swap(__float_as_uint(pmax), __float_as_uint(pmax), false, false);
     pmax = fmaxf(__uint_as_float(rr[0]), __uint_as_float(rr[1])); }
-  float mn;
-  if (__builtin_expect(__all(pmax - m_reg <= THRL), 1)) { mn = m_reg; alpha = 1.f; }
-  else { mn = fmaxf(m_reg, pmax); alpha = __builtin_amdgcn_exp2f(m_reg - mn); m_reg = mn; }
-#pragma unroll
-  for (int r = 0; r < 16; ++r) { p0[r] -= mn; p1[r] -= mn; }
+  if (!FIRST && __builtin_expect(__all(pmax <= THRL), 1)) { alpha = 1.f; }
+  else { const float delta = FIRST ? pmax : fmaxf(pmax, 0.f); alpha = FIRST ? 0.f : __builtin_amdgcn_exp2f(-delta); m_reg += delta;
+#pragma unroll
+    for (int r = 0; r < 16; ++r) { p0[r] -= delta; p1[r] -= delta; }
+    const float nm = -m_reg;
+#pragma unroll
+    for (int r = 0; r < 16; ++r) negm[r] = nm; }
 #pragma unroll
   for (int r = 0; r < 16; ++r) p0[r] = __builtin_amdgcn_exp2f(p0[r]);
 }
@@ -326,14 +357,13 @@
   PK4(p0, 0, pa0); PK4(p0, 8, pa1); PK4(p1, 0, pa2); PK4(p1, 8, pa3);
 #undef PK4
 }
-__device__ __forceinline__ void qkt(f32x16& p0, f32x16& p1, const char* Ks, const bf16x8* qr, int r32, int hi) {
-  p0 = f32x16{}; p1 = f32x16{};
+__device__ __forceinline__ void qkt(f32x16& p0, f32x16& p1, const char* Ks, const bf16x8* qr, const f32x16& negm, int r32, int hi) {
 #pragma unroll
   for (int d0 = 0; d0 < 6; ++d0) { const int cb = (d0 * 16 + hi * 8) * 2;
     const bf16x8 b0 = *reinterpret_cast<const bf16x8*>(Ks + r32 * KROW + cb);
     const bf16x8 b1 = *reinterpret_cast<const bf16x8*>(Ks + (32 + r32) * KROW + cb);
-    p0 = __builtin_amdgcn_mfma_f32_32x32x16_bf16(b0, qr[d0], p0, 0, 0, 0);
-    p1 = __builtin_amdgcn_mfma_f32_32x32x16_bf16(b1, qr[d0], p1, 0, 0, 0); }
+    if (d0 == 0) { p0 = __builtin_amdgcn_mfma_f32_32x32x16_bf16(b0, qr[0], negm, 0, 0, 0); p1 = __builtin_amdgcn_mfma_f32_32x32x16_bf16(b1, qr[0], negm, 0, 0, 0); }
+    else { p0 = __builtin_amdgcn_mfma_f32_32x32x16_bf16(b0, qr[d0], p0, 0, 0, 0); p1 = __builtin_amdgcn_mfma_f32_32x32x16_bf16(b1, qr[d0], p1, 0, 0, 0); } }
 }
 __device__ __forceinline__ int v_st(int k, int c) { const int kk = (k & ~0xC) | ((k & 4) << 1) | ((k & 8) >> 1); return ((kk >> 3) * 2 + (c >> 5)) * 512 + ((kk & 7) * 32 + (c & 31)) * 2; }
 __device__ __forceinline__ int v_rd_base(int lane) { return ((lane & 3) << 3) | (((lane >> 2) & 3) << 6) | (((lane >> 4) & 1) << 5) | (((lane >> 5) & 1) << 8); }
@@ -357,7 +387,7 @@
   const int tid = tid_fresh(), wid = tid >> 6, lane = tid & 63, r32 = lane & 31, hi = lane >> 5;
   char* V_lds = lds + OFF_V; char* K_lds = lds + OFF_K;
   float* ws = (float*)(lds + OFF_WS) + wid * 64; float* li_l = ws; float* al_l = ws + 32;
-  float m_reg = -1e30f, l_reg = 0; f32x16 o[2] = {}; bf16x8 qr[6];
+  float m_reg = 0.f, l_reg = 0; f32x16 o[2] = {}; bf16x8 qr[6]; f32x16 negm = {}; asm volatile("" : "+v"(negm));
   const unsigned short* Qw = Qb + (size_t)(wid * QBLK + r32) * DQK + hi * 8;
 #pragma unroll
   for (int d0 = 0; d0 < 6; ++d0) qr[d0] = *reinterpret_cast<const bf16x8*>(Qw + d0 * 16);
@@ -373,26 +403,26 @@
     _Pragma("unroll") for (int d = 0; d < 2; ++d) _Pragma("unroll") for (int r = 0; r < 16; ++r) o[d][r] *= al_l[crow(r, hi)]; } } while (0)
   f32x16 pA0, pA1, pB0, pB1; float alA, alB; bf16x8 pa0, pa1, pa2, pa3;
   SLOAD(0, 0); asm volatile("s_waitcnt vmcnt(0)" ::: "memory"); SWRITE(0, 0); __syncthreads();
-  qkt(pA0, pA1, K_lds, qr, r32, hi); partialSM(pA0, pA1, m_reg, alA);
+  qkt(pA0, pA1, K_lds, qr, negm, r32, hi); partialSM<true>(pA0, pA1, m_reg, negm, alA);
   SLOAD(1, KVBLK); SLOAD(0, 2 * KVBLK);
   SWAIT(); SWRITE(1, 1); __syncthreads();
   for (int j = 1; j + 1 < NT; j += 2) {
-    SBAR(); qkt(pB0, pB1, K_lds + SHM_K, qr, r32, hi);
+    SBAR(); qkt(pB0, pB1, K_lds + SHM_K, qr, negm, r32, hi);
     finishSM(pA0, pA1, alA, l_reg, pa0, pa1, pa2, pa3); SBAR();
     SLOAD(1, (j + 2) * KVBLK); SBAR();
-    pv_d0(o, vb0, pa0, pa1, pa2, pa3); partialSM(pB0, pB1, m_reg, alB);
+    pv_d0(o, vb0, pa0, pa1, pa2, pa3); partialSM<false>(pB0, pB1, m_reg, negm, alB);
     __syncthreads(); SWAIT(); SWRITE(0, 0);
     RESC(alB); __syncthreads();
-    SBAR(); qkt(pA0, pA1, K_lds, qr, r32, hi);
+    SBAR(); qkt(pA0, pA1, K_lds, qr, negm, r32, hi);
     finishSM(pB0, pB1, alB, l_reg, pa0, pa1, pa2, pa3); SBAR();
     if (j + 3 < NT) SLOAD(0, (j + 3) * KVBLK); SBAR();
-    pv_d0(o, vb0 + SHM_V, pa0, pa1, pa2, pa3); partialSM(pA0, pA1, m_reg, alA);
+    pv_d0(o, vb0 + SHM_V, pa0, pa1, pa2, pa3); partialSM<false>(pA0, pA1, m_reg, negm, alA);
     __syncthreads(); SWAIT(); SWRITE(1, 1);
     RESC(alA); __syncthreads();
   }
-  SBAR(); qkt(pB0, pB1, K_lds + SHM_K, qr, r32, hi);
+  SBAR(); qkt(pB0, pB1, K_lds + SHM_K, qr, negm, r32, hi);
   finishSM(pA0, pA1, alA, l_reg, pa0, pa1, pa2, pa3); SBAR();
-  pv_d0(o, vb0, pa0, pa1, pa2, pa3); partialSM(pB0, pB1, m_reg, alB);
+  pv_d0(o, vb0, pa0, pa1, pa2, pa3); partialSM<false>(pB0, pB1, m_reg, negm, alB);
   __syncthreads(); RESC(alB);
   finishSM(pB0, pB1, alB, l_reg, pa0, pa1, pa2, pa3); SBAR();
   pv_d0(o, vb0 + SHM_V, pa0, pa1, pa2, pa3);
@@ -423,7 +453,10 @@
 constexpr size_t WS_MODS = WS_CTL + CTL_BYTES;
 constexpr size_t WS_ROPE = WS_MODS + al256((size_t)9 * NMODV * 4);
 constexpr size_t WS_KTAB = WS_ROPE + al256((size_t)SEQ * 16 * 2 * 4);
-constexpr size_t WS_WGU1 = WS_KTAB + al256((size_t)SG * 2 * CH * 256 * 4);
+constexpr size_t WS_RS   = WS_KTAB + al256((size_t)SG * 2 * CH * 256 * 4);
+constexpr size_t WS_SHWI = WS_RS + al256((size_t)MT * 4 * 4);
+constexpr size_t WS_SHWG = WS_SHWI + al256((size_t)9 * DINP * 4);
+constexpr size_t WS_WGU1 = WS_SHWG + al256((size_t)9 * 2 * DFF * 4);
 constexpr size_t WS_WD1  = WS_WGU1 + al256((size_t)2 * DFF * DM * 2);
 constexpr size_t WS_WGU2 = WS_WD1 + al256((size_t)DM * DFF * 2);
 constexpr size_t WS_WD2  = WS_WGU2 + al256((size_t)2 * DFF * DM * 2);
@@ -448,6 +481,8 @@
 constexpr size_t WS_K    = WS_P + al256((size_t)MT * DINP * 4);
 constexpr size_t WS_END  = WS_H + al256((size_t)MT * DFF * 2);
 static_assert(WS_K + (size_t)NB * NH * SKV * DQK * 2 <= WS_END && WS_P + (size_t)MT * DINP * 4 <= WS_END, "overlays fit in H");
+constexpr size_t WS_A4 = WS_CQ;
+static_assert(WS_A4 + (size_t)NLAT * DM * 2 <= WS_H, "A4 overlay fits before H");
 static_assert(WS_END <= (size_t)512 * 1024 * 1024, "workspace map must fit 512 MiB");
 
 #define LAS __attribute__((address_space(3)))
@@ -575,6 +610,7 @@
     bf16* BTY = (bf16*)(ws + WS_BTY); bf16* BTE = (bf16*)(ws + WS_BTE); bf16* AU = (bf16*)(ws + WS_AU); float* EB = (float*)(ws + WS_E);
     bf16* A = (bf16*)(ws + WS_A); float* X1C = (float*)(ws + WS_X1C); bf16* CQ = (bf16*)(ws + WS_CQ); bf16* CKV = (bf16*)(ws + WS_CKV);
     bf16* VF = (bf16*)(ws + WS_V); bf16* ZS = (bf16*)(ws + WS_ZS); bf16* H = (bf16*)(ws + WS_H); float* P = (float*)(ws + WS_P); bf16* QF = (bf16*)(ws + WS_Q); bf16* KF = (bf16*)(ws + WS_K);
+    float* RS = (float*)(ws + WS_RS); float* SHWI = (float*)(ws + WS_SHWI); float* SHWG = (float*)(ws + WS_SHWG); bf16* A4 = (bf16*)(ws + WS_A4);
     float* X1 = ap->out;
 
         if constexpr (ph == 0) {
@@ -671,10 +707,10 @@
                 a.x = pk2(oim[0], oim[1]); a.y = pk2(oim[2], oim[3]); a.z = pk2(oim[4], oim[5]); a.w = pk2(oim[6], oim[7]); b2.x = pk2(oim[8], oim[9]); b2.y = pk2(oim[10], oim[11]); b2.z = pk2(oim[12], oim[13]); b2.w = pk2(oim[14], oim[15]);
                 *(v4u*)r1 = a; *(v4u*)(r1 + 8) = b2; }
         }
-        if constexpr (ph == 1 || ph == 4 || ph == 13) {
-            const int gi = ph == 1 ? I_GFFN1 : ph == 4 ? I_GMIX : I_GFFN2, msh = ph == 1 ? 0 : ph == 4 ? 3 : 6;
+        if constexpr (ph == 1) {
+            const int gi = I_GFFN1, msh = 0;
             const float* gvec = ap->in[gi];
-            const int nrows = ph == 13 ? NLAT : MT;
+            const int nrows = MT;
             for (int r = gw; r < nrows; r += NGW) {
                 const bool isc = r >= NLAT; const int mrow = isc ? NB : (r >> 12);
                 const float* src = ph == 1 ? (isc ? ap->in[I_CTX] + (size_t)(r - NLAT) * DM : ap->in[I_X] + (size_t)r * DM) : (isc ? X1C + (size_t)(r - NLAT) * DM : X1 + (size_t)r * DM);
@@ -704,25 +740,37 @@
                     bf16* dst = BTY + ((size_t)g * 1024 + t * 16 + co) * AUK + s * 16;
                     v4u a, b2; a.x = pk2(v[0], v[1]); a.y = pk2(v[2], v[3]); a.z = pk2(v[4], v[5]); a.w = pk2(v[6], v[7]); b2.x = pk2(v[8], v[9]); b2.y = pk2(v[10], v[11]); b2.z = pk2(v[12], v[13]); b2.w = pk2(v[14], v[15]);
                     *(v4u*)dst = a; *(v4u*)(dst + 8) = b2; }
+                for (int it = gw; it < DINP + 2 * DFF; it += NGW) { const bool isw = it < DINP; const int n = isw ? it : it - DINP; const bf16* wrow = (isw ? WIN : WGU2) + (size_t)n * DM + 16 * lane;
+                    const v4u w0 = *(const v4u*)wrow, w1 = *(const v4u*)(wrow + 8); const unsigned ww[8] = {w0.x, w0.y, w0.z, w0.w, w1.x, w1.y, w1.z, w1.w}; float wf[16];
+#pragma unroll
+                    for (int q = 0; q < 8; ++q) { wf[2 * q] = __builtin_bit_cast(float, ww[q] << 16); wf[2 * q + 1] = __builtin_bit_cast(float, ww[q] & 0xffff0000u); }
+                    float res = 0.f;
+                    for (int r = 0; r < 9; ++r) { const float* sh = MODS + (size_t)r * NMODV + (isw ? 3 : 6) * DM + 16 * lane; float d = 0.f;
+#pragma unroll
+                        for (int q = 0; q < 4; ++q) { const f32x4 x = *(const f32x4*)(sh + 4 * q); d += (x.x * wf[4 * q] + x.y * wf[4 * q + 1]) + (x.z * wf[4 * q + 2] + x.w * wf[4 * q + 3]); }
+                        d = wave_sum(d); if (lane == r) res = d; }
+                    if (lane < 9) (isw ? SHWI + (size_t)lane * DINP : SHWG + (size_t)lane * (2 * DFF))[n] = res; }
             }
         }
         if constexpr (ph == 2 || ph == 14) {
             const int M = ph == 2 ? MT : NLAT;
-            pg8::Gemm g{A, ph == 2 ? WGU1 : WGU2, DM, DM, DM}; pg8::StaticOrder S; S.init(M, 2 * DFF, G, bx);
-            pg8::EpiSwiGLU E{H, DFF};
-            pg8::gemm_phase<pg8::EpiSwiGLU, pg8::StaticOrder, true>(lds, g, S, E);
+            pg8::Gemm g{ph == 2 ? A : A4, ph == 2 ? WGU1 : WGU2, DM, DM, DM}; pg8::StaticOrder S; S.init(M, 2 * DFF, G, bx);
+            pg8::EpiSwiGLU<ph == 14> E{H, DFF, RS, SHWG};
+            pg8::gemm_phase<pg8::EpiSwiGLU<ph == 14>, pg8::StaticOrder, true>(lds, g, S, E);
         }
         if constexpr (ph == 3 || ph == 12 || ph == 15) {
             const int M = ph == 3 ? MT : NLAT;
             pg8::Gemm g{ph == 12 ? A : H, ph == 3 ? WD1 : ph == 12 ? WOUT : WD2, ph == 12 ? DM : DFF, ph == 12 ? DM : DFF, ph == 12 ? DM : DFF};
             pg8::StaticOrder S; S.init(M, DM, G, bx);
-            pg8::EpiResid E{ph == 3 ? ap->in[I_X] : X1, X1, ap->in[I_CTX], X1C, MODS + (ph == 3 ? 2 : ph == 12 ? 5 : 8) * DM, ph == 12 ? 1.0f : 0.5f};
-            pg8::gemm_phase<pg8::EpiResid, pg8::StaticOrder, true>(lds, g, S, E);
+            constexpr bool MODE = (ph != 15);
+            pg8::EpiResid<MODE> E{ph == 3 ? ap->in[I_X] : X1, X1, ap->in[I_CTX], X1C, MODS + (ph == 3 ? 2 : ph == 12 ? 5 : 8) * DM,
+                                  ap->in[ph == 3 ? I_GMIX : I_GFFN2], MODS + (ph == 3 ? 4 : 7) * DM, ph == 3 ? A : A4, RS, ph == 12 ? 1.0f : 0.5f};
+            pg8::gemm_phase<pg8::EpiResid<MODE>, pg8::StaticOrder, true>(lds, g, S, E);
         }
         if constexpr (ph == 5) {
             pg8::Gemm g{A, WIN, DM, DM, DM}; pg8::StaticOrder S; S.init(MT, DINP, G, bx);
-            pg8::EpiF32 E{P, DINP, 0};
-            pg8::gemm_phase<pg8::EpiF32, pg8::StaticOrder, true>(lds, g, S, E);
+            pg8::EpiF32<true> E{P, DINP, 0, RS, SHWI};
+            pg8::gemm_phase<pg8::EpiF32<true>, pg8::StaticOrder, true>(lds, g, S, E);
         }
         if constexpr (ph == 6) {
             for (int r = gw; r < MT; r += NGW) {
@@ -749,8 +797,8 @@
               pg8::gemm_phase<pg8::EpiQ, pg8::StaticOrder, true>(lds, g, S, E); }
             { pg8::Gemm g{CKV, WUKV, 256, 256, 256}; pg8::StaticOrder S; S.init(MT, 1536, G, bx); pg8::EpiKV E{KF, VF};
               pg8::gemm_phase<pg8::EpiKV, pg8::StaticOrder, true>(lds, g, S, E); }
-            { pg8::Gemm g{AU, BTE, 1024, AUK, 1024}; pg8::OrderE S{G, bx}; pg8::EpiF32 E{EB, 256, 1};
-              pg8::gemm_phase<pg8::EpiF32, pg8::OrderE, true>(lds, g, S, E); }
+            { pg8::Gemm g{AU, BTE, 1024, AUK, 1024}; pg8::OrderE S{G, bx}; pg8::EpiF32<false> E{EB, 256, 1, nullptr, nullptr};
+              pg8::gemm_phase<pg8::EpiF32<false>, pg8::OrderE, true>(lds, g, S, E); }
         }
         if constexpr (ph == 8) {
             { const int ci = vcu * NTHREADS + tid;
@@ -822,21 +870,19 @@
     __syncthreads();
     XcdBarrier bar = xcd_barrier_post((unsigned*)(get_args()->ws + WS_CTL) + 4096, (volatile LAS unsigned*)(lds + LDSCTL_OFF + 64));
     run_phase<0>(lds_raw); cg::this_grid().sync();
-    run_phase<1>(lds_raw); xcd_barrier(bar);
-    run_phase<2>(lds_raw); xcd_barrier(bar);
-    run_phase<3>(lds_raw); xcd_barrier(bar);
-    run_phase<4>(lds_raw); xcd_barrier(bar);
-    run_phase<5>(lds_raw); xcd_barrier(bar);
-    run_phase<6>(lds_raw); xcd_barrier(bar);
-    run_phase<7>(lds_raw); xcd_barrier(bar);
-    run_phase<8>(lds_raw); xcd_barrier(bar);
-    run_phase<9>(lds_raw); xcd_barrier(bar);
-    run_phase<10>(lds_raw); xcd_barrier(bar);
-    run_phase<11>(lds_raw); xcd_barrier(bar);
-    run_phase<12>(lds_raw); xcd_barrier(bar);
-    run_phase<13>(lds_raw); xcd_barrier(bar);
-    run_phase<14>(lds_raw); xcd_barrier(bar);
-    run_phase<15>(lds_raw); xcd_barrier(bar);
+    run_phase<1>(lds_raw); if (PROBE_DUP == 1) { xcd_barrier(bar); run_phase<1>(lds_raw); } xcd_barrier(bar);
+    run_phase<2>(lds_raw); if (PROBE_DUP == 2) { xcd_barrier(bar); run_phase<2>(lds_raw); } xcd_barrier(bar);
+    run_phase<3>(lds_raw); if (PROBE_DUP == 3) { xcd_barrier(bar); run_phase<3>(lds_raw); } xcd_barrier(bar);
+    run_phase<5>(lds_raw); if (PROBE_DUP == 5) { xcd_barrier(bar); run_phase<5>(lds_raw); } xcd_barrier(bar);
+    run_phase<6>(lds_raw); if (PROBE_DUP == 6) { xcd_barrier(bar); run_phase<6>(lds_raw); } xcd_barrier(bar);
+    run_phase<7>(lds_raw); if (PROBE_DUP == 7) { xcd_barrier(bar); run_phase<7>(lds_raw); } xcd_barrier(bar);
+    run_phase<8>(lds_raw); if (PROBE_DUP == 8) { xcd_barrier(bar); run_phase<8>(lds_raw); } xcd_barrier(bar);
+    run_phase<9>(lds_raw); if (PROBE_DUP == 9) { xcd_barrier(bar); run_phase<9>(lds_raw); } xcd_barrier(bar);
+    run_phase<10>(lds_raw); if (PROBE_DUP == 10) { xcd_barrier(bar); run_phase<10>(lds_raw); } xcd_barrier(bar);
+    run_phase<11>(lds_raw); if (PROBE_DUP == 11) { xcd_barrier(bar); run_phase<11>(lds_raw); } xcd_barrier(bar);
+    run_phase<12>(lds_raw); if (PROBE_DUP == 12) { xcd_barrier(bar); run_phase<12>(lds_raw); } xcd_barrier(bar);
+    run_phase<14>(lds_raw); if (PROBE_DUP == 14) { xcd_barrier(bar); run_phase<14>(lds_raw); } xcd_barrier(bar);
+    run_phase<15>(lds_raw); if (PROBE_DUP == 15) { xcd_barrier(bar); run_phase<15>(lds_raw); } xcd_barrier(bar);
     run_phase<16>(lds_raw);
 }
 #endif
```
